# Performance work log

Hardware: AMD Instinct MI355X
Metric: run time of the kernel (lower is better)

The kernel has to match this reference:

```python
"""Two consecutive layers of a hybrid autoregressive decoder trunk with DeepNorm post-normalisation.

Layer 0 (even): one combined input projection whose columns are split between two parallel head groups:
  A = causal chunked spatial-gating MLP (gMLP style; 4 groups x 128 channels; chunks of 128 positions;
      lower-triangular 128x128 position-mixing matrix per group),
  B = HGRN2 gated linear recurrence with state expansion (4 heads, 128x128 state per head), chunkwise form.
  Outputs are concatenated over head groups and mapped by one output projection.
Layer 1 (odd): C = MoBA block-sparse attention (16 heads; key blocks of 256; top-3 fully-past blocks chosen by
  q . mean(k) plus the causal own block; selected blocks are gathered) with ALiBi distance penalties.
Every layer then: cross-attention (4 heads) into 256 memory tokens, then a SwiGLU FFN.
Every sub-layer: x <- LayerNorm(alpha * x + f(x)), alpha = (2*DEPTH)^(1/4).

Inputs : x (BATCH, SEQ, D_MODEL), mem (BATCH, 256, D_MODEL), plus weights (see setup_inputs).
Output : (BATCH, SEQ, D_MODEL).
"""
import math
import jax
import jax.numpy as jnp
from jax import lax
import numpy as np

D_MODEL = 1024
BATCH = 8
SEQ = 2048
DEPTH = 2

MEM_LEN = 256
N_EVEN = (DEPTH + 1) // 2
N_ODD = DEPTH // 2
ALPHA = (2.0 * DEPTH) ** 0.25
BETA = (8.0 * DEPTH) ** -0.25
LN_EPS = 1e-5

GMLP_WIDTH = D_MODEL // 2
GMLP_GROUPS = 4
GMLP_GDIM = GMLP_WIDTH // GMLP_GROUPS
GMLP_CHUNK = 128
HGRN_WIDTH = D_MODEL // 2
HGRN_HEADS = 4
HGRN_DK = HGRN_WIDTH // HGRN_HEADS
HGRN_CHUNK = 64
EVEN_IN_WIDTH = 2 * GMLP_WIDTH + 4 * HGRN_WIDTH

MOBA_HEADS = 16
MOBA_HDIM = D_MODEL // MOBA_HEADS
MOBA_BLOCK = 256
MOBA_TOPK = 3
MOBA_QCHUNK = 16

MEM_HEADS = 4
MEM_HDIM = D_MODEL // MEM_HEADS

D_FF = int(math.ceil(8 * D_MODEL / 3 / 256)) * 256


def layer_norm(x, g, b):
    xf = x.astype(jnp.float32)
    mu = jnp.mean(xf, axis=-1, keepdims=True)
    var = jnp.mean(jnp.square(xf - mu), axis=-1, keepdims=True)
    return ((xf - mu) * lax.rsqrt(var + LN_EPS)).astype(x.dtype) * g + b


def rms_norm(x, g):
    xf = x.astype(jnp.float32)
    return (xf * lax.rsqrt(jnp.mean(jnp.square(xf), axis=-1, keepdims=True) + LN_EPS)).astype(x.dtype) * g


def alibi_slopes(n_heads):
    return jnp.asarray(2.0 ** (-8.0 * np.arange(1, n_heads + 1) / n_heads), dtype=jnp.float32)


def spatial_gating_unit(u, v, ws, bs, ln_g, ln_b):
    bsz, t_len, _ = u.shape
    v = layer_norm(v.reshape(bsz, t_len, GMLP_GROUPS, GMLP_GDIM),
                   ln_g.reshape(GMLP_GROUPS, GMLP_GDIM), ln_b.reshape(GMLP_GROUPS, GMLP_GDIM))
    v = v.reshape(bsz, t_len // GMLP_CHUNK, GMLP_CHUNK, GMLP_GROUPS, GMLP_GDIM)
    causal = jnp.tril(jnp.ones((GMLP_CHUNK, GMLP_CHUNK), dtype=bool))
    w = jnp.where(causal[None], ws, jnp.zeros_like(ws))
    s = jnp.einsum('gts,bnsgc->bntgc', w, v) + bs.T[:, :, None]
    return u * s.reshape(bsz, t_len, GMLP_WIDTH)


def hgrn2_recurrence(q, f_logit, i, lb):
    bsz, t_len, _ = q.shape
    n_chunks = t_len // HGRN_CHUNK

    def heads(z):
        return z.astype(jnp.float32).reshape(bsz, n_chunks, HGRN_CHUNK, HGRN_HEADS, HGRN_DK).transpose(0, 3, 1, 2, 4)

    f = lb + (1.0 - lb) * jax.nn.sigmoid(f_logit.astype(jnp.float32))
    q_c, k_c, v_c = heads(q), heads(1.0 - f), heads(i)
    cum = jnp.cumsum(heads(jnp.log(f)), axis=3)
    q_dec = q_c * jnp.exp(cum)
    k_dec = k_c * jnp.exp(-cum)
    k_tail = k_c * jnp.exp(cum[..., -1:, :] - cum)
    causal = jnp.tril(jnp.ones((HGRN_CHUNK, HGRN_CHUNK), dtype=bool))
    attn = jnp.where(causal, jnp.einsum('bhntk,bhnsk->bhnts', q_dec, k_dec), 0.0)
    o_intra = jnp.einsum('bhnts,bhnsv->bhntv', attn, v_c)
    chunk_decay = jnp.exp(cum[..., -1, :])
    chunk_update = jnp.einsum('bhnsk,bhnsv->bhnkv', k_tail, v_c)

    def step(state, inp):
        dec, upd = inp
        return dec[..., None] * state + upd, state

    s0 = jnp.zeros((bsz, HGRN_HEADS, HGRN_DK, HGRN_DK), jnp.float32)
    _, s_in = lax.scan(step, s0, (jnp.moveaxis(chunk_decay, 2, 0), jnp.moveaxis(chunk_update, 2, 0)))
    s_in = jnp.moveaxis(s_in, 0, 2)
    o = o_intra + jnp.einsum('bhntk,bhnkv->bhntv', q_dec, s_in)
    return o.transpose(0, 2, 3, 1, 4).reshape(bsz, t_len, HGRN_HEADS, HGRN_DK)


def even_mixer(x, w_in, w_out, a_ws, a_bs, a_ln_g, a_ln_b, b_norm_g, lb):
    bsz, t_len, _ = x.shape
    h = x @ w_in
    cuts = [GMLP_WIDTH, 2 * GMLP_WIDTH, 2 * GMLP_WIDTH + HGRN_WIDTH,
            2 * GMLP_WIDTH + 2 * HGRN_WIDTH, 2 * GMLP_WIDTH + 3 * HGRN_WIDTH]
    a_u, a_v, b_q, b_f, b_i, b_g = jnp.split(h, cuts, axis=-1)
    y_a = spatial_gating_unit(jax.nn.gelu(a_u), jax.nn.gelu(a_v), a_ws, a_bs, a_ln_g, a_ln_b)
    o = hgrn2_recurrence(b_q, b_f, jax.nn.silu(b_i), lb)
    gate = jax.nn.silu(b_g.astype(jnp.float32)).reshape(bsz, t_len, HGRN_HEADS, HGRN_DK)
    y_b = (rms_norm(o, b_norm_g.reshape(HGRN_HEADS, HGRN_DK).astype(jnp.float32)) * gate).astype(x.dtype)
    y = jnp.concatenate([y_a, y_b.reshape(bsz, t_len, HGRN_WIDTH)], axis=-1)
    return y @ w_out


def moba_attention(x, w_qkv, w_out):
    bsz, t_len, _ = x.shape
    n_blocks = -(-t_len // MOBA_BLOCK)
    pad = n_blocks * MOBA_BLOCK - t_len
    top_k = min(MOBA_TOPK, max(n_blocks - 1, 1))
    scale = MOBA_HDIM ** -0.5
    slopes = alibi_slopes(MOBA_HEADS)[None, :, None]
    qkv = (x @ w_qkv).reshape(bsz, t_len, 3, MOBA_HEADS, MOBA_HDIM).transpose(2, 0, 3, 1, 4)
    q, k, v = qkv[0], qkv[1], qkv[2]
    pad_cfg = ((0, 0), (0, 0), (0, pad), (0, 0))
    k_blocks = jnp.pad(k, pad_cfg).reshape(bsz, MOBA_HEADS, n_blocks, MOBA_BLOCK, MOBA_HDIM)
    v_blocks = jnp.pad(v, pad_cfg).reshape(bsz, MOBA_HEADS, n_blocks, MOBA_BLOCK, MOBA_HDIM)
    k_mean = jnp.mean(k_blocks.astype(jnp.float32), axis=3)
    q_block = jnp.arange(t_len) // MOBA_BLOCK
    fully_past = jnp.arange(n_blocks)[None, :] < q_block[:, None]
    affinity = jnp.einsum('bhtd,bhnd->bhtn', q.astype(jnp.float32), k_mean)
    affinity = jnp.where(fully_past, affinity, -jnp.inf)
    _, sel = lax.top_k(affinity, top_k)
    sel_valid = sel < q_block[:, None]
    b_idx = jnp.arange(bsz)[:, None, None, None]
    h_idx = jnp.arange(MOBA_HEADS)[None, :, None, None]
    key_offsets = jnp.arange(MOBA_BLOCK)

    def query_chunk(c):
        t0 = c * MOBA_QCHUNK
        q_c = lax.dynamic_slice_in_dim(q, t0, MOBA_QCHUNK, axis=2)
        sel_c = lax.dynamic_slice_in_dim(sel, t0, MOBA_QCHUNK, axis=2)
        valid_c = lax.dynamic_slice_in_dim(sel_valid, t0, MOBA_QCHUNK, axis=2)
        own = t0 // MOBA_BLOCK
        tq = t0 + jnp.arange(MOBA_QCHUNK)
        k_sel = k_blocks[b_idx, h_idx, sel_c]
        v_sel = v_blocks[b_idx, h_idx, sel_c]
        k_own = lax.dynamic_index_in_dim(k_blocks, own, axis=2, keepdims=False)
        v_own = lax.dynamic_index_in_dim(v_blocks, own, axis=2, keepdims=False)
        dist_sel = (tq[:, None, None] - (sel_c[..., None] * MOBA_BLOCK + key_offsets)).astype(jnp.float32)
        s_sel = (jnp.einsum('bhqd,bhqjsd->bhqjs', q_c, k_sel).astype(jnp.float32) * scale
                 - slopes[..., None, None] * dist_sel)
        s_sel = jnp.where(valid_c[..., None], s_sel, -jnp.inf).reshape(bsz, MOBA_HEADS, MOBA_QCHUNK, top_k * MOBA_BLOCK)
        dist_own = (tq[:, None] - (own * MOBA_BLOCK + key_offsets)[None, :]).astype(jnp.float32)
        s_own = (jnp.einsum('bhqd,bhsd->bhqs', q_c, k_own).astype(jnp.float32) * scale
                 - slopes[..., None] * dist_own)
        s_own = jnp.where(dist_own >= 0, s_own, -jnp.inf)
        p = jax.nn.softmax(jnp.concatenate([s_sel, s_own], axis=-1), axis=-1).astype(v.dtype)
        p_sel = p[..., :top_k * MOBA_BLOCK].reshape(bsz, MOBA_HEADS, MOBA_QCHUNK, top_k, MOBA_BLOCK)
        p_own = p[..., top_k * MOBA_BLOCK:]
        return (jnp.einsum('bhqjs,bhqjsd->bhqd', p_sel, v_sel)
                + jnp.einsum('bhqs,bhsd->bhqd', p_own, v_own))

    out = lax.map(query_chunk, jnp.arange(t_len // MOBA_QCHUNK))
    out = out.transpose(1, 0, 3, 2, 4).reshape(bsz, t_len, D_MODEL)
    return out @ w_out


def memory_cross_attention(x, mem, w_q, w_kv, w_o):
    bsz, t_len, _ = x.shape
    q = (x @ w_q).reshape(bsz, t_len, MEM_HEADS, MEM_HDIM)
    kv = (mem @ w_kv).reshape(bsz, mem.shape[1], 2, MEM_HEADS, MEM_HDIM)
    s = jnp.einsum('bthd,bmhd->bhtm', q, kv[:, :, 0]).astype(jnp.float32) * (MEM_HDIM ** -0.5)
    p = jax.nn.softmax(s, axis=-1).astype(x.dtype)
    o = jnp.einsum('bhtm,bmhd->bthd', p, kv[:, :, 1]).reshape(bsz, t_len, D_MODEL)
    return o @ w_o


def swiglu_ffn(x, w_in, w_out):
    gate, up = jnp.split(x @ w_in, 2, axis=-1)
    return (jax.nn.silu(gate) * up) @ w_out


def setup_inputs(seed: int = 0) -> dict:
    key = jax.random.key(seed)
    ks = jax.random.split(key, 24)

    def nrm(k, shape, std):
        return jax.random.normal(k, shape, jnp.float32) * std

    d_inv = D_MODEL ** -0.5
    mix_w = GMLP_WIDTH + HGRN_WIDTH
    return {
        'x': nrm(ks[0], (BATCH, SEQ, D_MODEL), 1.0),
        'mem': nrm(ks[1], (BATCH, MEM_LEN, D_MODEL), 1.0),
        'ln_g': 1.0 + nrm(ks[2], (DEPTH, 3, D_MODEL), 0.02),
        'ln_b': nrm(ks[3], (DEPTH, 3, D_MODEL), 0.02),
        'x_wq': nrm(ks[4], (DEPTH, D_MODEL, D_MODEL), d_inv),
        'x_wkv': jnp.concatenate([nrm(ks[5], (DEPTH, D_MODEL, D_MODEL), d_inv),
                                  nrm(ks[6], (DEPTH, D_MODEL, D_MODEL), d_inv * BETA)], axis=-1),
        'x_wo': nrm(ks[7], (DEPTH, D_MODEL, D_MODEL), d_inv * BETA),
        'ffn_w_in': nrm(ks[8], (DEPTH, D_MODEL, 2 * D_FF), d_inv),
        'ffn_w_out': nrm(ks[9], (DEPTH, D_FF, D_MODEL), D_FF ** -0.5 * BETA),
        'ev_w_in': nrm(ks[10], (N_EVEN, D_MODEL, EVEN_IN_WIDTH), d_inv),
        'ev_w_out': nrm(ks[11], (N_EVEN, mix_w, D_MODEL), mix_w ** -0.5 * BETA),
        'a_ws': nrm(ks[12], (N_EVEN, GMLP_GROUPS, GMLP_CHUNK, GMLP_CHUNK), GMLP_CHUNK ** -0.5),
        'a_bs': 1.0 + nrm(ks[13], (N_EVEN, GMLP_GROUPS, GMLP_CHUNK), 0.1),
        'a_ln_g': 1.0 + nrm(ks[14], (N_EVEN, GMLP_WIDTH), 0.02),
        'a_ln_b': nrm(ks[15], (N_EVEN, GMLP_WIDTH), 0.02),
        'b_norm_g': 1.0 + nrm(ks[16], (N_EVEN, HGRN_WIDTH), 0.02),
        'hgrn_lb_logits': nrm(ks[17], (N_EVEN + 1, HGRN_WIDTH), 0.1),
        'od_w_qkv': jnp.concatenate([nrm(ks[18], (N_ODD, D_MODEL, 2 * D_MODEL), d_inv),
                                     nrm(ks[19], (N_ODD, D_MODEL, D_MODEL), d_inv * BETA)], axis=-1),
        'od_w_out': nrm(ks[20], (N_ODD, D_MODEL, D_MODEL), d_inv * BETA),
    }


def reference(x, mem, ln_g, ln_b, x_wq, x_wkv, x_wo, ffn_w_in, ffn_w_out, ev_w_in, ev_w_out,
              a_ws, a_bs, a_ln_g, a_ln_b, b_norm_g, hgrn_lb_logits, od_w_qkv, od_w_out):
    lb_all = jnp.cumsum(jax.nn.softmax(hgrn_lb_logits.astype(jnp.float32), axis=0), axis=0)
    for l in range(DEPTH):
        j = l // 2
        if l % 2 == 0:
            y = even_mixer(x, ev_w_in[j], ev_w_out[j], a_ws[j], a_bs[j], a_ln_g[j], a_ln_b[j],
                           b_norm_g[j], lb_all[j])
        else:
            y = moba_attention(x, od_w_qkv[j], od_w_out[j])
        x = layer_norm(ALPHA * x + y, ln_g[l, 0], ln_b[l, 0])
        x = layer_norm(ALPHA * x + memory_cross_attention(x, mem, x_wq[l], x_wkv[l], x_wo[l]),
                       ln_g[l, 1], ln_b[l, 1])
        x = layer_norm(ALPHA * x + swiglu_ffn(x, ffn_w_in[l], ffn_w_out[l]), ln_g[l, 2], ln_b[l, 2])
    return x
```

## Files before the change

### kernel.hip

```cpp
#include <hip/hip_runtime.h>
#include <hip/hip_cooperative_groups.h>
#include <cstdio>
#include <cstdint>
namespace cg = cooperative_groups;

#ifndef MULTI_LAUNCH
#define MULTI_LAUNCH 0
#endif

#ifndef PHMASK
#define PHMASK 0xFFFFFFFFu
#endif
#define EN(x) ((PHMASK >> (x)) & 1u)
#define DI __device__ __forceinline__
typedef unsigned short u16;
typedef short bf16x8 __attribute__((ext_vector_type(8)));
typedef float f32x4 __attribute__((ext_vector_type(4)));
typedef unsigned u32x4 __attribute__((ext_vector_type(4)));
typedef unsigned u32x2 __attribute__((ext_vector_type(2)));

constexpr int NT = 16384, DM = 1024, SEQ = 2048;
constexpr int DFF = 2816;
constexpr float ALPHA = 1.41421356237309515f;
constexpr float LN_EPS = 1e-5f;
constexpr int LDS_MAIN = 73728;
constexpr int LDS_BYTES = LDS_MAIN + 16;
constexpr int NPHASE = 26;

constexpr size_t MB = 1u << 20;
constexpr size_t O_WT_EVIN = 0;
constexpr size_t O_WT_EVOUT = O_WT_EVIN + 6 * MB;
constexpr size_t O_WT_WQ = O_WT_EVOUT + 2 * MB;
constexpr size_t O_WT_WKV = O_WT_WQ + 4 * MB;
constexpr size_t O_WT_WO = O_WT_WKV + 8 * MB;
constexpr size_t O_WT_FIN = O_WT_WO + 4 * MB;
constexpr size_t O_WT_FOUT = O_WT_FIN + 22 * MB;
constexpr size_t O_WT_QKV = O_WT_FOUT + 11 * MB;
constexpr size_t O_WT_ODOUT = O_WT_QKV + 6 * MB;
constexpr size_t O_XB = O_WT_ODOUT + 2 * MB;
constexpr size_t O_H = O_XB + 32 * MB;
constexpr size_t O_YM = O_H + 96 * MB;
constexpr size_t O_MEMB = O_YM + 32 * MB;
constexpr size_t O_KVK = O_MEMB + 4 * MB;
constexpr size_t O_KVV = O_KVK + 8 * MB;
constexpr size_t O_KM = O_KVV + 8 * MB;
constexpr size_t O_BAR = O_KM + MB;
constexpr size_t WS_END = O_BAR + MB;

struct Params { const float* in[19]; float* out; char* ws; int ph0, ph1; int use_cg, pad; };

DI int get_tid() { int t = threadIdx.x; asm volatile("" : "+v"(t)); return t; }
DI u16 f2bf(float x) { unsigned u = __float_as_uint(x); u += 0x7fffu + ((u >> 16) & 1u); return (u16)(u >> 16); }
DI float bf2f(u16 h) { return __uint_as_float(((unsigned)h) << 16); }
DI unsigned pack2(float a, float b) { return (unsigned)f2bf(a) | ((unsigned)f2bf(b) << 16); }
DI f32x4 mfma16(bf16x8 a, bf16x8 b, f32x4 c) { return __builtin_amdgcn_mfma_f32_16x16x32_bf16(a, b, c, 0, 0, 0); }
DI bf16x8 mk8(u32x2 lo, u32x2 hi) { u32x4 t; t.x = lo.x; t.y = lo.y; t.z = hi.x; t.w = hi.y; return __builtin_bit_cast(bf16x8, t); }
DI bf16x8 pack8(f32x4 a, f32x4 b) { u32x4 t; t.x = pack2(a[0], a[1]); t.y = pack2(a[2], a[3]); t.z = pack2(b[0], b[1]); t.w = pack2(b[2], b[3]); return __builtin_bit_cast(bf16x8, t); }
DI float gelu_tanh(float x) { float y = 0.7978845608028654f * (x + 0.044715f * x * x * x); float t = 1.f - 2.f / (1.f + __expf(2.f * y)); return 0.5f * x * (1.f + t); }
DI float sigmoidf(float x) { return 1.f / (1.f + __expf(-x)); }
DI float siluf(float x) { return x / (1.f + __expf(-x)); }


#define XB_TMO      128
#define XB_XCNT(j)  (256  + 64 * (j))
#define XB_XSUB(j)  (1280 + 64 * (j))
#define XB_XGEN(j)  (2304 + 64 * (j))
#define XB_TOP      3328
#define XB_TOPGEN   3392
#define XCD_BAR_WORDS 3456
#define XB_SPIN_CAP (1u << 18)
#define LAS __attribute__((address_space(3)))
DI unsigned xb_ld(unsigned* p) { return __hip_atomic_load(p, __ATOMIC_RELAXED, __HIP_MEMORY_SCOPE_AGENT); }
DI unsigned xb_add(unsigned* p, unsigned v) { return __hip_atomic_fetch_add(p, v, __ATOMIC_RELAXED, __HIP_MEMORY_SCOPE_AGENT); }
DI unsigned xb_xcc_id() { return (unsigned)__builtin_amdgcn_s_getreg((3 << 11) | 20) & 0xFu; }
#define XB_SPIN(cond, bar) do { unsigned _sp = 0; while (cond) { __builtin_amdgcn_s_sleep(1); \
    if ((++_sp & 255u) == 0u) { if (xb_ld(&(bar)[XB_TMO])) break; if (_sp > XB_SPIN_CAP) { atomicAdd(&(bar)[XB_TMO], 1u); break; } } } } while (0)
struct XcdBarrier { unsigned* bar; unsigned x; volatile LAS unsigned* st; };
DI XcdBarrier xcd_barrier_post(unsigned* bar, volatile LAS unsigned* st) {
    XcdBarrier b; b.bar = bar; b.x = xb_xcc_id(); b.st = st;
    if (threadIdx.x == 0) (void)xb_add(&bar[XB_XCNT(b.x)], 1u);
    return b;
}
DI void xcd_barrier_complete(unsigned* bar, unsigned x, unsigned& nloc, unsigned& nx) {
    const unsigned G = gridDim.x * gridDim.y * gridDim.z;
    unsigned sum, cnt, mine, sp = 0u;
    for (;;) {
        sum = 0u; cnt = 0u; mine = 0u;
#pragma unroll
        for (unsigned j = 0; j < 16; ++j) { const unsigned c = xb_ld(&bar[XB_XCNT(j)]); sum += c; cnt += (c > 0u) ? 1u : 0u; mine = (j == x) ? c : mine; }
        if (sum == G) break;
        __builtin_amdgcn_s_sleep(1);
        if ((++sp & 255u) == 0u) { if (xb_ld(&bar[XB_TMO])) break; if (sp > XB_SPIN_CAP) { atomicAdd(&bar[XB_TMO], 1u); break; } }
    }
    nloc = mine > 0u ? mine : 1u; nx = cnt > 0u ? cnt : 1u;
}
DI void xcd_barrier(const XcdBarrier& b) {
    asm volatile("s_waitcnt vmcnt(0)" ::: "memory");
    __syncthreads();
    if (threadIdx.x == 0) {
        unsigned* bar = b.bar;
        __builtin_amdgcn_s_waitcnt(0);
        unsigned nloc = b.st[0], nx = b.st[1];
        if (nloc == 0u) { xcd_barrier_complete(bar, b.x, nloc, nx); b.st[0] = nloc; b.st[1] = nx; }
        const unsigned old = xb_add(&bar[XB_XSUB(b.x)], 1u);
        const unsigned gen = old / nloc;
        if (old + 1u == (gen + 1u) * nloc) {
            __builtin_amdgcn_fence(__ATOMIC_RELEASE, "agent");
            asm volatile("s_waitcnt vmcnt(0)" ::: "memory");
            const unsigned og = xb_add(&bar[XB_TOP], 1u);
            const unsigned tg = og / nx;
            if (og + 1u == (tg + 1u) * nx) xb_add(&bar[XB_TOPGEN], 1u);
            else XB_SPIN(xb_ld(&bar[XB_TOPGEN]) == tg, bar);
            __builtin_amdgcn_fence(__ATOMIC_ACQUIRE, "agent");
            xb_add(&bar[XB_XGEN(b.x)], 1u);
            asm volatile("s_waitcnt vmcnt(0)" ::: "memory");
        } else {
            XB_SPIN(xb_ld(&bar[XB_XGEN(b.x)]) == gen, bar);
            __builtin_amdgcn_fence(__ATOMIC_ACQUIRE, "agent");
            asm volatile("s_waitcnt vmcnt(0)" ::: "memory");
        }
    }
    __syncthreads();
}

constexpr int LDT = 72;
DI void tile_map(int t, int nN, int GM, int& pm, int& pn) {
    const int x = t & 7, idx = t >> 3;
    const int per_group = GM * nN, g = idx / per_group, r = idx % per_group;
    pm = x + 8 * (g * GM + (r % GM)); pn = r / GM;
}

template <class Epi>
DI void gemm_tile(const u16* __restrict__ A, int lda, const u16* __restrict__ Bt, int ldb, int K, int row0, int col0, char* lds, const Epi& epi) {
    const int tid = get_tid(), lane = tid & 63, w = tid >> 6, wr = w >> 1, wc = w & 1, fr = lane & 15, fq = lane >> 4;
    u16* sA = (u16*)lds;
    u16* sB = sA + 2 * 128 * LDT;
    const int lr = tid >> 3, lc = (tid & 7) * 8;
    const u16* gA = A + (size_t)(row0 + lr) * lda + lc;
    const u16* gB = Bt + (size_t)(col0 + lr) * ldb + lc;
    u32x4 ra[4], rb[4];
    f32x4 acc[4][4];
#pragma unroll
    for (int i = 0; i < 4; ++i)
#pragma unroll
        for (int j = 0; j < 4; ++j) acc[i][j] = (f32x4){0.f, 0.f, 0.f, 0.f};
    const int nk = K >> 6;
#ifdef GREP
    for (int rep = 0; rep < GREP; ++rep) {
    if (rep) {
#pragma unroll
        for (int i = 0; i < 4; ++i)
#pragma unroll
            for (int j = 0; j < 4; ++j) acc[i][j] = acc[i][j] * 0.f;
    }
#endif
#pragma unroll
    for (int i = 0; i < 4; ++i) { ra[i] = *(const u32x4*)(gA + (size_t)i * 32 * lda); rb[i] = *(const u32x4*)(gB + (size_t)i * 32 * ldb); }
#pragma unroll
    for (int i = 0; i < 4; ++i) { *(u32x4*)(sA + (lr + i * 32) * LDT + lc) = ra[i]; *(u32x4*)(sB + (lr + i * 32) * LDT + lc) = rb[i]; }
    __syncthreads();
    for (int kt = 0; kt < nk; ++kt) {
        const int st = kt & 1;
        if (kt + 1 < nk) {
#pragma unroll
            for (int i = 0; i < 4; ++i) { ra[i] = *(const u32x4*)(gA + (size_t)i * 32 * lda + (kt + 1) * 64); rb[i] = *(const u32x4*)(gB + (size_t)i * 32 * ldb + (kt + 1) * 64); }
        }
        const u16* cA = sA + st * 128 * LDT + (wr * 64 + fr) * LDT + fq * 8;
        const u16* cB = sB + st * 128 * LDT + (wc * 64 + fr) * LDT + fq * 8;
#pragma unroll
        for (int ks = 0; ks < 2; ++ks) {
            bf16x8 a[4], b[4];
#pragma unroll
            for (int i = 0; i < 4; ++i) { a[i] = *(const bf16x8*)(cA + i * 16 * LDT + ks * 32); b[i] = *(const bf16x8*)(cB + i * 16 * LDT + ks * 32); }
#pragma unroll
            for (int i = 0; i < 4; ++i)
#pragma unroll
                for (int j = 0; j < 4; ++j) acc[i][j] = mfma16(a[i], b[j], acc[i][j]);
        }
        if (kt + 1 < nk) {
            const int s2 = st ^ 1;
#pragma unroll
            for (int i = 0; i < 4; ++i) { *(u32x4*)(sA + s2 * 128 * LDT + (lr + i * 32) * LDT + lc) = ra[i]; *(u32x4*)(sB + s2 * 128 * LDT + (lr + i * 32) * LDT + lc) = rb[i]; }
        }
        __syncthreads();
    }
#ifdef GREP
    }
#endif
    epi(acc, row0 + wr * 64, col0 + wc * 64, fr, fq);
}

#define EPI_LOOP _Pragma("unroll") for (int mi = 0; mi < 4; ++mi) _Pragma("unroll") for (int ni = 0; ni < 4; ++ni) _Pragma("unroll") for (int i = 0; i < 4; ++i)

struct EpiH0 {
    u16* H; const float* lbl;
    DI void operator()(const f32x4 (&acc)[4][4], int rb, int cb, int fr, int fq) const {
        const int region = cb >> 9;
        EPI_LOOP {
            const int row = rb + mi * 16 + fq * 4 + i, col = cb + ni * 16 + fr;
            float v = acc[mi][ni][i];
            if (region <= 1) v = gelu_tanh(v);
            else if (region == 3) { const int c = col - 1536; const float lb = 1.f / (1.f + __expf(lbl[512 + c] - lbl[c])); v = __logf(lb + (1.f - lb) * sigmoidf(v)); }
            else if (region >= 4) v = siluf(v);
            H[(size_t)row * 3072 + col] = f2bf(v);
        }
    }
};
struct EpiKV {
    u16* Kd; u16* Vt;
    DI void operator()(const f32x4 (&acc)[4][4], int rb, int cb, int fr, int fq) const {
        if (cb < 1024) {
            EPI_LOOP { const int row = rb + mi * 16 + fq * 4 + i, col = cb + ni * 16 + fr; Kd[(size_t)row * 1024 + col] = f2bf(acc[mi][ni][i]); }
        } else {
#pragma unroll
            for (int mi = 0; mi < 4; ++mi)
#pragma unroll
                for (int ni = 0; ni < 4; ++ni) {
                    const int row = rb + mi * 16 + fq * 4, c = cb - 1024 + ni * 16 + fr, b = row >> 8, m = row & 255, h = c >> 8, d = c & 255;
                    u32x2 o; o.x = pack2(acc[mi][ni][0], acc[mi][ni][1]); o.y = pack2(acc[mi][ni][2], acc[mi][ni][3]);
                    *(u32x2*)(Vt + ((size_t)((b * 4 + h) * 256 + d)) * 256 + m) = o;
                }
        }
    }
};
struct EpiZ {
    const float* res; float* out;
    DI void operator()(const f32x4 (&acc)[4][4], int rb, int cb, int fr, int fq) const {
        EPI_LOOP { const size_t o = (size_t)(rb + mi * 16 + fq * 4 + i) * 1024 + cb + ni * 16 + fr; out[o] = ALPHA * res[o] + acc[mi][ni][i]; }
    }
};
struct EpiBf {
    u16* D; int ld; float scale;
    DI void operator()(const f32x4 (&acc)[4][4], int rb, int cb, int fr, int fq) const {
        EPI_LOOP { D[(size_t)(rb + mi * 16 + fq * 4 + i) * ld + cb + ni * 16 + fr] = f2bf(acc[mi][ni][i] * scale); }
    }
};
struct EpiFFN {
    u16* Hd;
    DI void operator()(const f32x4 (&acc)[4][4], int rb, int cb, int fr, int fq) const {
        const int grp = cb >> 6;
#pragma unroll
        for (int mi = 0; mi < 4; ++mi)
#pragma unroll
            for (int ni = 0; ni < 2; ++ni)
#pragma unroll
                for (int i = 0; i < 4; ++i) {
                    const float g = acc[mi][ni][i], u = acc[mi][ni + 2][i];
                    Hd[(size_t)(rb + mi * 16 + fq * 4 + i) * DFF + grp * 32 + ni * 16 + fr] = f2bf(siluf(g) * u);
                }
    }
};
struct EpiQKV1 {
    u16* Q; u16* Kd; u16* Vt;
    DI void operator()(const f32x4 (&acc)[4][4], int rb, int cb, int fr, int fq) const {
        if (cb < 1024) {
            EPI_LOOP { Q[(size_t)(rb + mi * 16 + fq * 4 + i) * 1024 + cb + ni * 16 + fr] = f2bf(acc[mi][ni][i] * 0.125f); }
        } else if (cb < 2048) {
            EPI_LOOP { Kd[(size_t)(rb + mi * 16 + fq * 4 + i) * 1024 + cb - 1024 + ni * 16 + fr] = f2bf(acc[mi][ni][i]); }
        } else {
#pragma unroll
            for (int mi = 0; mi < 4; ++mi)
#pragma unroll
                for (int ni = 0; ni < 4; ++ni) {
                    const int row = rb + mi * 16 + fq * 4, c = cb - 2048 + ni * 16 + fr, b = row >> 11, t = row & 2047, h = c >> 6, d = c & 63;
                    u32x2 o; o.x = pack2(acc[mi][ni][0], acc[mi][ni][1]); o.y = pack2(acc[mi][ni][2], acc[mi][ni][3]);
                    *(u32x2*)(Vt + ((size_t)((b * 16 + h) * 64 + d)) * 2048 + t) = o;
                }
        }
    }
};

template <class Epi>
DI void gemm_phase(const u16* A, int lda, const u16* Bt, int ldb, int K, int nM, int nN, int GM, char* lds, const Epi& epi, int t_begin, int t_total_before) {
    (void)t_begin;
    const int ntile = nM * nN;
    for (int t = blockIdx.x; t < t_total_before + ntile; t += gridDim.x) {
        if (t < t_total_before) continue;
        int pm, pn; tile_map(t - t_total_before, nN, GM, pm, pn);
        gemm_tile(A, lda, Bt, ldb, K, pm * 128, pn * 128, lds, epi);
    }
}

DI void transpose_item(const float* __restrict__ W, int K, int N, u16* __restrict__ WT, int perm, int item, float* scr) {
    const int ntn = N >> 6, kb = item / ntn, nb = item % ntn, k0 = kb * 64, n0 = nb * 64, tid = get_tid();
    __syncthreads();
#pragma unroll
    for (int i = 0; i < 16; ++i) { const int kk = i * 4 + (tid >> 6), nn = tid & 63; scr[kk * 65 + nn] = W[(size_t)(k0 + kk) * N + n0 + nn]; }
    __syncthreads();
    const int n = tid >> 2, c = tid & 3;
    const float* s = scr + (c * 16) * 65 + n;
    u32x4 o0, o1;
    o0.x = pack2(s[0 * 65], s[1 * 65]); o0.y = pack2(s[2 * 65], s[3 * 65]); o0.z = pack2(s[4 * 65], s[5 * 65]); o0.w = pack2(s[6 * 65], s[7 * 65]);
    o1.x = pack2(s[8 * 65], s[9 * 65]); o1.y = pack2(s[10 * 65], s[11 * 65]); o1.z = pack2(s[12 * 65], s[13 * 65]); o1.w = pack2(s[14 * 65], s[15 * 65]);
    int nsrc = n0 + n, drow = nsrc;
    if (perm) { if (nsrc < DFF) drow = (nsrc >> 5) * 64 + (nsrc & 31); else { const int n2 = nsrc - DFF; drow = (n2 >> 5) * 64 + 32 + (n2 & 31); } }
    u32x4* dst = (u32x4*)(WT + (size_t)drow * K + k0 + c * 16);
    dst[0] = o0; dst[1] = o1;
}

DI void phase_prep(const Params& p, char* lds) {
    float* scr = (float*)lds;
    char* ws = p.ws;
    constexpr int T1 = 16 * 48, TS = 16 * 16, TKV = 16 * 32, TFI = 16 * 88, TFO = 44 * 16;
    constexpr int NTR = T1 + TS + 2 * TS + 2 * TKV + 2 * TS + 2 * TFI + 2 * TFO + T1 + TS;
    constexpr int NXC = NT * DM / 2048, NMC = 2048 * DM / 2048;
    for (int it = blockIdx.x; it < NTR + NXC + NMC; it += gridDim.x) {
        int r = it;
        if (r < NTR) {
            if (r < T1) { transpose_item(p.in[9], 1024, 3072, (u16*)(ws + O_WT_EVIN), 0, r, scr); continue; } r -= T1;
            if (r < TS) { transpose_item(p.in[10], 1024, 1024, (u16*)(ws + O_WT_EVOUT), 0, r, scr); continue; } r -= TS;
            if (r < 2 * TS) { const int l = r / TS; transpose_item(p.in[4] + (size_t)l * 1024 * 1024, 1024, 1024, (u16*)(ws + O_WT_WQ + l * 2 * MB), 0, r % TS, scr); continue; } r -= 2 * TS;
            if (r < 2 * TKV) { const int l = r / TKV; transpose_item(p.in[5] + (size_t)l * 1024 * 2048, 1024, 2048, (u16*)(ws + O_WT_WKV + l * 4 * MB), 0, r % TKV, scr); continue; } r -= 2 * TKV;
            if (r < 2 * TS) { const int l = r / TS; transpose_item(p.in[6] + (size_t)l * 1024 * 1024, 1024, 1024, (u16*)(ws + O_WT_WO + l * 2 * MB), 0, r % TS, scr); continue; } r -= 2 * TS;
            if (r < 2 * TFI) { const int l = r / TFI; transpose_item(p.in[7] + (size_t)l * 1024 * 5632, 1024, 5632, (u16*)(ws + O_WT_FIN + l * 11 * MB), 1, r % TFI, scr); continue; } r -= 2 * TFI;
            if (r < 2 * TFO) { const int l = r / TFO; transpose_item(p.in[8] + (size_t)l * 2816 * 1024, 2816, 1024, (u16*)(ws + O_WT_FOUT + l * (11 * MB / 2)), 0, r % TFO, scr); continue; } r -= 2 * TFO;
            if (r < T1) { transpose_item(p.in[17], 1024, 3072, (u16*)(ws + O_WT_QKV), 0, r, scr); continue; } r -= T1;
            transpose_item(p.in[18], 1024, 1024, (u16*)(ws + O_WT_ODOUT), 0, r, scr);
            continue;
        }
        r -= NTR;
        const float* src; u16* dst;
        if (r < NXC) { src = p.in[0]; dst = (u16*)(ws + O_XB); } else { r -= NXC; src = p.in[1]; dst = (u16*)(ws + O_MEMB); }
        const size_t e = (size_t)r * 2048 + get_tid() * 8;
        const f32x4 a = *(const f32x4*)(src + e), b = *(const f32x4*)(src + e + 4);
        u32x4 o; o.x = pack2(a[0], a[1]); o.y = pack2(a[2], a[3]); o.z = pack2(b[0], b[1]); o.w = pack2(b[2], b[3]);
        *(u32x4*)(dst + e) = o;
    }
}

DI void phase_ln(const float* __restrict__ g, const float* __restrict__ bta, float* xio, u16* xb) {
    const int tid = get_tid(), lane = tid & 63, gw = blockIdx.x * 4 + (tid >> 6), nw = gridDim.x * 4;
    for (int row = gw; row < NT; row += nw) {
        f32x4* xr = (f32x4*)(xio + (size_t)row * 1024);
        f32x4 v[4]; float s = 0.f;
#pragma unroll
        for (int j = 0; j < 4; ++j) { v[j] = xr[lane + 64 * j]; s += (v[j][0] + v[j][1]) + (v[j][2] + v[j][3]); }
#pragma unroll
        for (int o = 1; o < 64; o <<= 1) s += __shfl_xor(s, o);
        const float mean = s * (1.f / 1024.f); float q = 0.f;
#pragma unroll
        for (int j = 0; j < 4; ++j) { v[j] = v[j] - mean; q += (v[j][0] * v[j][0] + v[j][1] * v[j][1]) + (v[j][2] * v[j][2] + v[j][3] * v[j][3]); }
#pragma unroll
        for (int o = 1; o < 64; o <<= 1) q += __shfl_xor(q, o);
        const float rstd = rsqrtf(q * (1.f / 1024.f) + LN_EPS);
#pragma unroll
        for (int j = 0; j < 4; ++j) {
            const f32x4 gg = ((const f32x4*)g)[lane + 64 * j], bb = ((const f32x4*)bta)[lane + 64 * j];
            const f32x4 y = v[j] * rstd * gg + bb;
            xr[lane + 64 * j] = y;
            u32x2 o; o.x = pack2(y[0], y[1]); o.y = pack2(y[2], y[3]);
            ((u32x2*)(xb + (size_t)row * 1024))[lane + 64 * j] = o;
        }
    }
}

DI void gmlp_item(const Params& p, int item, char* lds) {
    const int tid = get_tid(), lane = tid & 63, w = tid >> 6, wr = w >> 1, wc = w & 1, fr = lane & 15, fq = lane >> 4;
    const int g = item & 3, n = (item >> 2) & 15, b = item >> 6;
    const u16* H = (const u16*)(p.ws + O_H);
    u16* YM = (u16*)(p.ws + O_YM);
    u16* sW = (u16*)lds; u16* sV = sW + 128 * 136;
    const size_t row_base = (size_t)b * SEQ + n * 128;
    __syncthreads();
    {
        const float* Wg = p.in[11] + (size_t)g * 128 * 128;
#pragma unroll 4
        for (int c = tid; c < 128 * 32; c += 256) {
            const int t = c >> 5, s4 = (c & 31) * 4;
            const f32x4 v = *(const f32x4*)(Wg + t * 128 + s4);
            u32x2 o; o.x = pack2(s4 + 0 <= t ? v[0] : 0.f, s4 + 1 <= t ? v[1] : 0.f); o.y = pack2(s4 + 2 <= t ? v[2] : 0.f, s4 + 3 <= t ? v[3] : 0.f);
            *(u32x2*)(sW + t * 136 + s4) = o;
        }
    }
    {
        const int r = tid >> 1, half = tid & 1;
        const u16* src = H + (row_base + r) * 3072 + 512 + g * 128 + half * 64;
        float x[64]; float s = 0.f;
#pragma unroll
        for (int j = 0; j < 8; ++j) {
            const u32x4 q = *(const u32x4*)(src + j * 8);
#pragma unroll
            for (int e = 0; e < 4; ++e) { x[j * 8 + 2 * e] = __uint_as_float(q[e] << 16); x[j * 8 + 2 * e + 1] = __uint_as_float(q[e] & 0xffff0000u); }
        }
#pragma unroll
        for (int j = 0; j < 64; ++j) s += x[j];
        s += __shfl_xor(s, 1);
        const float mean = s * (1.f / 128.f); float q2 = 0.f;
#pragma unroll
        for (int j = 0; j < 64; ++j) { x[j] -= mean; q2 += x[j] * x[j]; }
        q2 += __shfl_xor(q2, 1);
        const float rstd = rsqrtf(q2 * (1.f / 128.f) + LN_EPS);
        const float* lg = p.in[13] + g * 128 + half * 64; const float* lb = p.in[14] + g * 128 + half * 64;
#pragma unroll
        for (int j = 0; j < 64; ++j) sV[(half * 64 + j) * 136 + r] = f2bf(x[j] * rstd * lg[j] + lb[j]);
    }
    __syncthreads();
    f32x4 acc[4][4];
#pragma unroll
    for (int i = 0; i < 4; ++i)
#pragma unroll
        for (int j = 0; j < 4; ++j) acc[i][j] = (f32x4){0.f, 0.f, 0.f, 0.f};
    const u16* cA = sW + (wr * 64 + fr) * 136 + fq * 8;
    const u16* cB = sV + (wc * 64 + fr) * 136 + fq * 8;
#pragma unroll
    for (int ks = 0; ks < 4; ++ks) {
        bf16x8 a[4], bb[4];
#pragma unroll
        for (int i = 0; i < 4; ++i) { a[i] = *(const bf16x8*)(cA + i * 16 * 136 + ks * 32); bb[i] = *(const bf16x8*)(cB + i * 16 * 136 + ks * 32); }
#pragma unroll
        for (int i = 0; i < 4; ++i)
#pragma unroll
            for (int j = 0; j < 4; ++j) acc[i][j] = mfma16(a[i], bb[j], acc[i][j]);
    }
    const float* bs = p.in[12] + g * 128;
#pragma unroll
    for (int mi = 0; mi < 4; ++mi)
#pragma unroll
        for (int i = 0; i < 4; ++i) {
            const int t = wr * 64 + mi * 16 + fq * 4 + i; const float bt = bs[t];
#pragma unroll
            for (int ni = 0; ni < 4; ++ni) {
                const int c = wc * 64 + ni * 16 + fr;
                const float u = bf2f(H[(row_base + t) * 3072 + g * 128 + c]);
                YM[(row_base + t) * 1024 + g * 128 + c] = f2bf(u * (acc[mi][ni][i] + bt));
            }
        }
}

template <int ROWS, int COLS, int LD>
DI void stage_tile(u16* s, const u16* g, int ld) {
    constexpr int CPR = COLS / 8, TOT = ROWS * CPR;
    const int tid = get_tid();
#pragma unroll
    for (int c0 = 0; c0 < TOT; c0 += 256) { const int c = c0 + tid, r = c / CPR, cc = (c % CPR) * 8; *(u32x4*)(s + r * LD + cc) = *(const u32x4*)(g + (size_t)r * ld + cc); }
}

DI void hgrn_prep_cum(const u16* src, int th, int ch, float* sTot, float (&cum)[32], float& total) {
    float run = 0.f;
#pragma unroll
    for (int j = 0; j < 32; ++j) { run += bf2f(src[(size_t)j * 3072 + 1536]); cum[j] = run; }
    sTot[th * 128 + ch] = run;
    __syncthreads();
    const float t0 = sTot[ch], t1 = sTot[128 + ch], off = th ? t0 : 0.f;
    total = t0 + t1;
#pragma unroll
    for (int j = 0; j < 32; ++j) cum[j] += off;
}

DI void hgrnA_item(const Params& p, int item, char* lds) {
    const int tid = get_tid(), lane = tid & 63, w = tid >> 6, fr = lane & 15, fq = lane >> 4;
    const int n = item & 31, bh = item >> 5, h = bh & 3, b = bh >> 2;
    const u16* H = (const u16*)(p.ws + O_H);
    u16* YM = (u16*)(p.ws + O_YM);
    float* U = p.out + (size_t)item * 16384;
    float* DEC = (float*)(p.ws + O_KM + 512 * 1024) + (size_t)item * 128;
    u16* sQ = (u16*)lds;
    u16* sKd = sQ + 64 * 136;
    u16* sKt = sKd + 64 * 136;
    u16* sI = sKt + 128 * 72;
    float* sTot = (float*)(sI + 128 * 72);
    u16* sAt = sKd;
    const int ch = tid & 127, th = tid >> 7;
    const size_t row_base = (size_t)b * SEQ + n * 64;
    __syncthreads();
    {
        const u16* src = H + (row_base + th * 32) * 3072 + h * 128 + ch;
        float cum[32]; float total;
        hgrn_prep_cum(src, th, ch, sTot, cum, total);
        if (th == 0) DEC[ch] = __expf(total);
        float prev = th ? sTot[ch] : 0.f;
#pragma unroll
        for (int j8 = 0; j8 < 4; ++j8) {
            unsigned kt[4], iv[4];
#pragma unroll
            for (int jj = 0; jj < 8; ++jj) {
                const int j = j8 * 8 + jj;
                const float c = cum[j], lf = c - prev; prev = c;
                const float q = bf2f(src[(size_t)j * 3072 + 1024]);
                const unsigned ivv = src[(size_t)j * 3072 + 2048];
                const float kc = 1.f - __expf(lf);
                sQ[(th * 32 + j) * 136 + ch] = f2bf(q * __expf(c));
                sKd[(th * 32 + j) * 136 + ch] = f2bf(kc * __expf(-c));
                const unsigned ktv = f2bf(kc * __expf(total - c));
                if (jj & 1) { kt[jj >> 1] |= ktv << 16; iv[jj >> 1] |= ivv << 16; } else { kt[jj >> 1] = ktv; iv[jj >> 1] = ivv; }
            }
            *(u32x4*)(sKt + ch * 72 + th * 32 + j8 * 8) = (u32x4){kt[0], kt[1], kt[2], kt[3]};
            *(u32x4*)(sI + ch * 72 + th * 32 + j8 * 8) = (u32x4){iv[0], iv[1], iv[2], iv[3]};
        }
    }
    __syncthreads();
    f32x4 at[4];
#pragma unroll
    for (int nt = 0; nt < 4; ++nt) at[nt] = (f32x4){0.f, 0.f, 0.f, 0.f};
#pragma unroll
    for (int ks = 0; ks < 4; ++ks) {
        const bf16x8 a = *(const bf16x8*)(sQ + (16 * w + fr) * 136 + ks * 32 + fq * 8);
#pragma unroll
        for (int nt = 0; nt < 4; ++nt) { const bf16x8 bb = *(const bf16x8*)(sKd + (nt * 16 + fr) * 136 + ks * 32 + fq * 8); at[nt] = mfma16(a, bb, at[nt]); }
    }
    __syncthreads();
#pragma unroll
    for (int nt = 0; nt < 4; ++nt)
#pragma unroll
        for (int i = 0; i < 4; ++i) { const int t = 16 * w + fq * 4 + i, s = nt * 16 + fr; sAt[t * 72 + s] = f2bf(s <= t ? at[nt][i] : 0.f); }
    __syncthreads();
    {
        f32x4 oacc[4][2];
#pragma unroll
        for (int mt = 0; mt < 4; ++mt) { oacc[mt][0] = (f32x4){0.f, 0.f, 0.f, 0.f}; oacc[mt][1] = (f32x4){0.f, 0.f, 0.f, 0.f}; }
#pragma unroll
        for (int ks = 0; ks < 2; ++ks) {
            bf16x8 bb[2];
#pragma unroll
            for (int nt = 0; nt < 2; ++nt) bb[nt] = *(const bf16x8*)(sI + (32 * w + nt * 16 + fr) * 72 + ks * 32 + fq * 8);
#pragma unroll
            for (int mt = 0; mt < 4; ++mt) {
                const bf16x8 a = *(const bf16x8*)(sAt + (mt * 16 + fr) * 72 + ks * 32 + fq * 8);
                oacc[mt][0] = mfma16(a, bb[0], oacc[mt][0]); oacc[mt][1] = mfma16(a, bb[1], oacc[mt][1]);
            }
        }
#pragma unroll
        for (int mt = 0; mt < 4; ++mt)
#pragma unroll
            for (int nt = 0; nt < 2; ++nt)
#pragma unroll
                for (int i = 0; i < 4; ++i)
                    YM[(row_base + mt * 16 + fq * 4 + i) * 1024 + 512 + h * 128 + 32 * w + nt * 16 + fr] = f2bf(oacc[mt][nt][i]);
    }
    {
        f32x4 u[2][8];
#pragma unroll
        for (int mt = 0; mt < 2; ++mt)
#pragma unroll
            for (int nt = 0; nt < 8; ++nt) u[mt][nt] = (f32x4){0.f, 0.f, 0.f, 0.f};
#pragma unroll
        for (int ks = 0; ks < 2; ++ks) {
            bf16x8 a[2];
#pragma unroll
            for (int mt = 0; mt < 2; ++mt) a[mt] = *(const bf16x8*)(sI + (32 * w + mt * 16 + fr) * 72 + ks * 32 + fq * 8);
#pragma unroll
            for (int nt = 0; nt < 8; ++nt) {
                const bf16x8 bb = *(const bf16x8*)(sKt + (nt * 16 + fr) * 72 + ks * 32 + fq * 8);
                u[0][nt] = mfma16(a[0], bb, u[0][nt]); u[1][nt] = mfma16(a[1], bb, u[1][nt]);
            }
        }
#pragma unroll
        for (int mt = 0; mt < 2; ++mt)
#pragma unroll
            for (int nt = 0; nt < 8; ++nt)
#pragma unroll
                for (int i = 0; i < 4; ++i) U[(32 * w + mt * 16 + fq * 4 + i) * 128 + nt * 16 + fr] = u[mt][nt][i];
    }
}

DI void hgrn_scan(const Params& p) {
    const int tid = get_tid();
    const float* U = p.out;
    const float* DEC = (const float*)(p.ws + O_KM + 512 * 1024);
    u16* ST = (u16*)(p.ws + O_XB);
    for (int idx = blockIdx.x * 256 + tid; idx < 32 * 4096; idx += gridDim.x * 256) {
        const int bh = idx >> 12, e4 = (idx & 4095) * 4, k = e4 & 127;
        f32x4 s = (f32x4){0.f, 0.f, 0.f, 0.f};
#pragma unroll 8
        for (int n = 0; n < 32; ++n) {
            const size_t item = (size_t)bh * 32 + n;
            const f32x4 u = *(const f32x4*)(U + item * 16384 + e4);
            const f32x4 d = *(const f32x4*)(DEC + item * 128 + k);
            u32x2 o; o.x = pack2(s[0], s[1]); o.y = pack2(s[2], s[3]);
            *(u32x2*)(ST + item * 16384 + e4) = o;
            s = d * s + u;
        }
    }
}

DI void hgrnC_item(const Params& p, int item, char* lds) {
    const int tid = get_tid(), lane = tid & 63, w = tid >> 6, fr = lane & 15, fq = lane >> 4;
    const int n = item & 31, bh = item >> 5, h = bh & 3, b = bh >> 2;
    const u16* H = (const u16*)(p.ws + O_H);
    u16* YM = (u16*)(p.ws + O_YM);
    const u16* ST = (const u16*)(p.ws + O_XB) + (size_t)item * 16384;
    u16* sQ = (u16*)lds;
    u16* sS = sQ + 64 * 136;
    float* sTot = (float*)(sS + 128 * 136);
    float* sSsq = sTot + 256;
    const float* gn = p.in[15] + h * 128;
    const int ch = tid & 127, th = tid >> 7;
    const size_t row_base = (size_t)b * SEQ + n * 64;
    __syncthreads();
    stage_tile<128, 128, 136>(sS, ST, 128);
    {
        const u16* src = H + (row_base + th * 32) * 3072 + h * 128 + ch;
        float cum[32]; float total;
        hgrn_prep_cum(src, th, ch, sTot, cum, total);
#pragma unroll
        for (int j = 0; j < 32; ++j) sQ[(th * 32 + j) * 136 + ch] = f2bf(bf2f(src[(size_t)j * 3072 + 1024]) * __expf(cum[j]));
    }
    __syncthreads();
    f32x4 oacc[4][2];
#pragma unroll
    for (int mt = 0; mt < 4; ++mt) { oacc[mt][0] = (f32x4){0.f, 0.f, 0.f, 0.f}; oacc[mt][1] = (f32x4){0.f, 0.f, 0.f, 0.f}; }
#pragma unroll
    for (int ks = 0; ks < 4; ++ks) {
        bf16x8 bb[2];
#pragma unroll
        for (int nt = 0; nt < 2; ++nt) bb[nt] = *(const bf16x8*)(sS + (32 * w + nt * 16 + fr) * 136 + ks * 32 + fq * 8);
#pragma unroll
        for (int mt = 0; mt < 4; ++mt) {
            const bf16x8 a = *(const bf16x8*)(sQ + (mt * 16 + fr) * 136 + ks * 32 + fq * 8);
            oacc[mt][0] = mfma16(a, bb[0], oacc[mt][0]); oacc[mt][1] = mfma16(a, bb[1], oacc[mt][1]);
        }
    }
#pragma unroll
    for (int mt = 0; mt < 4; ++mt)
#pragma unroll
        for (int i = 0; i < 4; ++i) {
#pragma unroll
            for (int nt = 0; nt < 2; ++nt) oacc[mt][nt][i] += bf2f(YM[(row_base + mt * 16 + fq * 4 + i) * 1024 + 512 + h * 128 + 32 * w + nt * 16 + fr]);
            float q = oacc[mt][0][i] * oacc[mt][0][i] + oacc[mt][1][i] * oacc[mt][1][i];
            q += __shfl_xor(q, 1); q += __shfl_xor(q, 2); q += __shfl_xor(q, 4); q += __shfl_xor(q, 8);
            if (fr == 0) sSsq[w * 64 + mt * 16 + fq * 4 + i] = q;
        }
    __syncthreads();
#pragma unroll
    for (int mt = 0; mt < 4; ++mt)
#pragma unroll
        for (int i = 0; i < 4; ++i) {
            const int t = mt * 16 + fq * 4 + i;
            const float tot = (sSsq[t] + sSsq[64 + t]) + (sSsq[128 + t] + sSsq[192 + t]);
            const float r = rsqrtf(tot * (1.f / 128.f) + LN_EPS);
#pragma unroll
            for (int nt = 0; nt < 2; ++nt) {
                const int v = 32 * w + nt * 16 + fr;
                const float gate = bf2f(H[(row_base + t) * 3072 + 2560 + h * 128 + v]);
                YM[(row_base + t) * 1024 + 512 + h * 128 + v] = f2bf(oacc[mt][nt][i] * r * gn[v] * gate);
            }
        }
}

template <int NDC, class MaskF>
DI void attn_keytile(const u16* Kg, int ldk, const u16* Vtg, int ldv, const bf16x8 (&bq)[NDC * 2], f32x4 (&oacc)[NDC * 4], float& m, float& l,
                     u16* sK, u16* sV, const MaskF& maskf, int fr, int fq) {
    f32x4 sacc[8];
#pragma unroll
    for (int i = 0; i < 8; ++i) sacc[i] = (f32x4){0.f, 0.f, 0.f, 0.f};
#pragma unroll
    for (int dc = 0; dc < NDC; ++dc) {
        __syncthreads();
        stage_tile<128, 64, 72>(sK, Kg + dc * 64, ldk);
        __syncthreads();
#pragma unroll
        for (int ks = 0; ks < 2; ++ks)
#pragma unroll
            for (int mt = 0; mt < 8; ++mt) { const bf16x8 a = *(const bf16x8*)(sK + (mt * 16 + fr) * 72 + ks * 32 + fq * 8); sacc[mt] = mfma16(a, bq[dc * 2 + ks], sacc[mt]); }
    }
    float mx = -1e30f;
#pragma unroll
    for (int mt = 0; mt < 8; ++mt)
#pragma unroll
        for (int i = 0; i < 4; ++i) { const float s = maskf(sacc[mt][i], mt * 16 + fq * 4 + i); sacc[mt][i] = s; mx = fmaxf(mx, s); }
    mx = fmaxf(mx, __shfl_xor(mx, 16)); mx = fmaxf(mx, __shfl_xor(mx, 32));
    const float mnew = fmaxf(m, mx), corr = __expf(m - mnew);
    l *= corr;
#pragma unroll
    for (int i = 0; i < NDC * 4; ++i) oacc[i] = oacc[i] * corr;
    float ps = 0.f;
#pragma unroll
    for (int mt = 0; mt < 8; ++mt)
#pragma unroll
        for (int i = 0; i < 4; ++i) { const float pe = __expf(sacc[mt][i] - mnew); ps += pe; sacc[mt][i] = pe; }
    l += ps; m = mnew;
    bf16x8 pb[4];
#pragma unroll
    for (int s = 0; s < 4; ++s) pb[s] = pack8(sacc[2 * s], sacc[2 * s + 1]);
#pragma unroll
    for (int dc = 0; dc < NDC; ++dc) {
        __syncthreads();
        stage_tile<64, 128, 136>(sV, Vtg + (size_t)dc * 64 * ldv, ldv);
        __syncthreads();
#pragma unroll
        for (int s = 0; s < 4; ++s)
#pragma unroll
            for (int mt = 0; mt < 4; ++mt) {
                const u16* va = sV + (mt * 16 + fr) * 136 + 32 * s + fq * 4;
                const bf16x8 a = mk8(*(const u32x2*)va, *(const u32x2*)(va + 16));
                oacc[dc * 4 + mt] = mfma16(a, pb[s], oacc[dc * 4 + mt]);
            }
    }
}

struct MaskNone { DI float operator()(float s, int) const { return s; } };
struct MaskMoba {
    int key0, tq, qblk; unsigned sel; float slope;
    DI float operator()(float s, int key) const {
        const int tk = key0 + key, j = key0 >> 8;
        const bool ok = (j < qblk) ? ((sel >> j) & 1u) : (tk <= tq);
        return ok ? s - slope * (float)(tq - tk) : -1e30f;
    }
};

DI void cross_item(const Params& p, int l, int item, char* lds) {
    const int tid = get_tid(), lane = tid & 63, w = tid >> 6, fr = lane & 15, fq = lane >> 4;
    const int qt = item & 31, h = (item >> 5) & 3, b = item >> 7;
    const u16* Q = (const u16*)(p.ws + O_H);
    const u16* Kd = (const u16*)(p.ws + O_KVK + l * 4 * MB);
    const u16* Vt = (const u16*)(p.ws + O_KVV + l * 4 * MB);
    u16* O = (u16*)(p.ws + O_YM);
    u16* sK = (u16*)lds; u16* sV = sK + 128 * 72;
    const size_t qrow = (size_t)b * SEQ + qt * 64 + w * 16 + fr;
    bf16x8 bq[8];
#pragma unroll
    for (int i = 0; i < 8; ++i) bq[i] = *(const bf16x8*)(Q + qrow * 1024 + h * 256 + i * 32 + fq * 8);
    f32x4 oacc[16];
#pragma unroll
    for (int i = 0; i < 16; ++i) oacc[i] = (f32x4){0.f, 0.f, 0.f, 0.f};
    float m = -1e30f, lsum = 0.f;
    MaskNone mk;
    for (int kt = 0; kt < 2; ++kt)
        attn_keytile<4>(Kd + ((size_t)b * 256 + kt * 128) * 1024 + h * 256, 1024, Vt + ((size_t)(b * 4 + h) * 256) * 256 + kt * 128, 256, bq, oacc, m, lsum, sK, sV, mk, fr, fq);
    lsum += __shfl_xor(lsum, 16); lsum += __shfl_xor(lsum, 32);
    const float inv = 1.f / lsum;
#pragma unroll
    for (int i = 0; i < 16; ++i) {
        u32x2 o; o.x = pack2(oacc[i][0] * inv, oacc[i][1] * inv); o.y = pack2(oacc[i][2] * inv, oacc[i][3] * inv);
        *(u32x2*)(O + qrow * 1024 + h * 256 + i * 16 + fq * 4) = o;
    }
}

DI void moba_item(const Params& p, int item, char* lds) {
    const int tid = get_tid(), lane = tid & 63, w = tid >> 6, fr = lane & 15, fq = lane >> 4;
    const int qt = 31 - (item >> 7), bh = item & 127, h = bh & 15, b = bh >> 4;
    const u16* Q = (const u16*)(p.ws + O_H);
    const u16* Kd = (const u16*)(p.ws + O_H + 32 * MB);
    const u16* Vt = (const u16*)(p.ws + O_H + 64 * MB);
    const float* KM = (const float*)(p.ws + O_KM);
    u16* O = (u16*)(p.ws + O_YM);
    u16* sK = (u16*)lds; u16* sV = sK + 128 * 72;
    const int q0 = qt * 64, qblk = q0 >> 8, tq = q0 + w * 16 + fr;
    const size_t qrow = (size_t)b * SEQ + tq;
    bf16x8 bq[2];
#pragma unroll
    for (int i = 0; i < 2; ++i) bq[i] = *(const bf16x8*)(Q + qrow * 1024 + h * 64 + i * 32 + fq * 8);
    unsigned sel = 0;
    if (qblk > 0) {
        float aff[8];
#pragma unroll
        for (int j = 0; j < 8; ++j) aff[j] = 0.f;
        const u16* qp = Q + qrow * 1024 + h * 64;
        const float* km = KM + (size_t)bh * 8 * 64;
#pragma unroll
        for (int d8 = 0; d8 < 8; ++d8) {
            const u32x4 qv = *(const u32x4*)(qp + d8 * 8);
            float qf[8];
#pragma unroll
            for (int e = 0; e < 4; ++e) { qf[2 * e] = __uint_as_float(qv[e] << 16); qf[2 * e + 1] = __uint_as_float(qv[e] & 0xffff0000u); }
#pragma unroll
            for (int j = 0; j < 7; ++j)
                if (j < qblk) {
#pragma unroll
                    for (int e = 0; e < 8; ++e) aff[j] += qf[e] * km[j * 64 + d8 * 8 + e];
                }
        }
#pragma unroll
        for (int j = 0; j < 7; ++j) {
            int rank = 0;
#pragma unroll
            for (int j2 = 0; j2 < 7; ++j2) if (j2 < qblk && j2 != j && (aff[j2] > aff[j] || (aff[j2] == aff[j] && j2 < j))) ++rank;
            if (j < qblk && rank < 3) sel |= 1u << j;
        }
    }
    f32x4 oacc[4];
#pragma unroll
    for (int i = 0; i < 4; ++i) oacc[i] = (f32x4){0.f, 0.f, 0.f, 0.f};
    float m = -1e30f, lsum = 0.f;
    MaskMoba mk; mk.tq = tq; mk.qblk = qblk; mk.sel = sel; mk.slope = exp2f(-0.5f * (float)(h + 1));
    for (int kt = q0 >> 7; kt >= 0; --kt) {
        mk.key0 = kt * 128;
        attn_keytile<1>(Kd + ((size_t)b * SEQ + kt * 128) * 1024 + h * 64, 1024, Vt + ((size_t)(b * 16 + h) * 64) * 2048 + kt * 128, 2048, bq, oacc, m, lsum, sK, sV, mk, fr, fq);
    }
    lsum += __shfl_xor(lsum, 16); lsum += __shfl_xor(lsum, 32);
    const float inv = 1.f / lsum;
#pragma unroll
    for (int i = 0; i < 4; ++i) {
        u32x2 o; o.x = pack2(oacc[i][0] * inv, oacc[i][1] * inv); o.y = pack2(oacc[i][2] * inv, oacc[i][3] * inv);
        *(u32x2*)(O + qrow * 1024 + h * 64 + i * 16 + fq * 4) = o;
    }
}

DI void kmean_item(const Params& p, int item, char* lds) {
    const int tid = get_tid(), d = tid & 63, part = tid >> 6;
    const int j = item & 7, bh = item >> 3, h = bh & 15, b = bh >> 4;
    const u16* Kd = (const u16*)(p.ws + O_H + 32 * MB) + ((size_t)b * SEQ + j * 256 + part * 64) * 1024 + h * 64 + d;
    float* red = (float*)lds;
    float s = 0.f;
#pragma unroll 8
    for (int i = 0; i < 64; ++i) s += bf2f(Kd[(size_t)i * 1024]);
    __syncthreads();
    red[part * 64 + d] = s;
    __syncthreads();
    if (part == 0) ((float*)(p.ws + O_KM))[(size_t)item * 64 + d] = ((red[d] + red[64 + d]) + (red[128 + d] + red[192 + d])) * (1.f / 256.f);
}

__global__ void __launch_bounds__(256, 2) mega(Params p) {
    extern __shared__ __attribute__((aligned(16))) char lds[];
    cg::grid_group grid = cg::this_grid();
    char* ws = p.ws;
    volatile LAS unsigned* xst = (volatile LAS unsigned*)(lds + LDS_MAIN);
    if (threadIdx.x == 0) { xst[0] = 0u; xst[1] = 0u; xst[2] = 0u; xst[3] = 0u; }
    __syncthreads();
    const XcdBarrier xb = xcd_barrier_post((unsigned*)(ws + O_BAR), xst);
    u16* XB = (u16*)(ws + O_XB); u16* Hb = (u16*)(ws + O_H); u16* YM = (u16*)(ws + O_YM);
    for (int pi = p.ph0; pi < p.ph1; ++pi) {
        const int ph = pi < 3 ? pi : (pi < 5 ? 21 + pi : pi - 2);
        const int l = (ph >= 12 && ph < 24) ? 1 : 0;
#ifdef DUPMASK
        for (int rep = 0; rep < (((DUPMASK >> ph) & 1u) ? 2 : 1); ++rep)
#endif
        switch (ph) {
        case 0: if (EN(0)) phase_prep(p, lds); break;
        case 1: {
            EpiH0 e0; e0.H = Hb; e0.lbl = p.in[16];
            gemm_phase(XB, 1024, (const u16*)(ws + O_WT_EVIN), 1024, 1024, 128, 24, 8, lds, e0, 0, 0);
            for (int l2 = 0; l2 < 2; ++l2) {
                EpiKV ek; ek.Kd = (u16*)(ws + O_KVK + l2 * 4 * MB); ek.Vt = (u16*)(ws + O_KVV + l2 * 4 * MB);
                gemm_phase((const u16*)(ws + O_MEMB), 1024, (const u16*)(ws + O_WT_WKV + l2 * 4 * MB), 1024, 1024, 16, 16, 2, lds, ek, 0, 3072 + l2 * 256);
            }
        } break;
        case 2: { for (int it = blockIdx.x; it < 1024 + 512; it += gridDim.x) { if (it < 1024) hgrnA_item(p, it, lds); else gmlp_item(p, it - 1024, lds); } } break;
        case 24: hgrn_scan(p); break;
        case 25: { for (int it = blockIdx.x; it < 1024; it += gridDim.x) hgrnC_item(p, it, lds); } break;
        case 3: { EpiZ e; e.res = p.in[0]; e.out = p.out; gemm_phase(YM, 1024, (const u16*)(ws + O_WT_EVOUT), 1024, 1024, 128, 8, 8, lds, e, 0, 0); } break;
        case 4: case 8: case 11: case 16: case 20: case 23: {
            const int k = (ph == 4 || ph == 16) ? 0 : ((ph == 8 || ph == 20) ? 1 : 2);
            phase_ln(p.in[2] + (l * 3 + k) * 1024, p.in[3] + (l * 3 + k) * 1024, p.out, XB);
        } break;
        case 5: case 17: { EpiBf e; e.D = Hb; e.ld = 1024; e.scale = 0.0625f; gemm_phase(XB, 1024, (const u16*)(ws + O_WT_WQ + l * 2 * MB), 1024, 1024, 128, 8, 8, lds, e, 0, 0); } break;
        case 6: case 18: { for (int it = blockIdx.x; it < 1024; it += gridDim.x) if (EN(6)) cross_item(p, l, it, lds); } break;
        case 7: case 19: { EpiZ e; e.res = p.out; e.out = p.out; gemm_phase(YM, 1024, (const u16*)(ws + O_WT_WO + l * 2 * MB), 1024, 1024, 128, 8, 8, lds, e, 0, 0); } break;
        case 9: case 21: { EpiFFN e; e.Hd = Hb; gemm_phase(XB, 1024, (const u16*)(ws + O_WT_FIN + l * 11 * MB), 1024, 1024, 128, 44, 8, lds, e, 0, 0); } break;
        case 10: case 22: { EpiZ e; e.res = p.out; e.out = p.out; gemm_phase(Hb, DFF, (const u16*)(ws + O_WT_FOUT + l * (11 * MB / 2)), DFF, DFF, 128, 8, 8, lds, e, 0, 0); } break;
        case 12: { EpiQKV1 e; e.Q = Hb; e.Kd = (u16*)(ws + O_H + 32 * MB); e.Vt = (u16*)(ws + O_H + 64 * MB); gemm_phase(XB, 1024, (const u16*)(ws + O_WT_QKV), 1024, 1024, 128, 24, 8, lds, e, 0, 0); } break;
        case 13: { for (int it = blockIdx.x; it < 1024; it += gridDim.x) kmean_item(p, it, lds); } break;
        case 14: { for (int it = blockIdx.x; it < 4096; it += gridDim.x) if (EN(14)) moba_item(p, it, lds); } break;
        case 15: { EpiZ e; e.res = p.out; e.out = p.out; gemm_phase(YM, 1024, (const u16*)(ws + O_WT_ODOUT), 1024, 1024, 128, 8, 8, lds, e, 0, 0); } break;
        default: break;
        }
        if (pi + 1 < p.ph1) { if (p.use_cg) grid.sync(); else xcd_barrier(xb); }
    }
}

extern "C" void kernel_launch(void* const* d_in, const int* in_sizes, int n_in, void* d_out, int out_size, void* d_ws, size_t ws_size, hipStream_t stream) {
    static int grid = 0;
    if (grid == 0) {
        if (n_in != 19 || ws_size < WS_END) { fprintf(stderr, "kernel_launch: unexpected n_in %d / ws %zu (need %zu)\n", n_in, ws_size, (size_t)WS_END); grid = -1; return; }
        int dev = 0, cus = 0, per_cu = 0;
        hipGetDevice(&dev);
        hipDeviceGetAttribute(&cus, hipDeviceAttributeMultiprocessorCount, dev);
        if (hipFuncSetAttribute((const void*)mega, hipFuncAttributeMaxDynamicSharedMemorySize, LDS_BYTES) != hipSuccess) { fprintf(stderr, "hipFuncSetAttribute failed\n"); grid = -1; return; }
        if (hipOccupancyMaxActiveBlocksPerMultiprocessor(&per_cu, (const void*)mega, 256, LDS_BYTES) != hipSuccess || per_cu < 1) { fprintf(stderr, "occupancy query failed\n"); grid = -1; return; }
        if (per_cu > 2) per_cu = 2;
        grid = cus * per_cu;
        grid -= grid % 8;
        fprintf(stderr, "kernel_launch: grid %d (cus %d per_cu %d)\n", grid, cus, per_cu);
    }
    if (grid < 0) return;
    Params p{};
    for (int i = 0; i < 19; ++i) p.in[i] = (const float*)d_in[i];
    p.out = (float*)d_out; p.ws = (char*)d_ws;
#if MULTI_LAUNCH
    for (int ph = 0; ph < NPHASE; ++ph) {
        p.ph0 = ph; p.ph1 = ph + 1;
        hipLaunchKernelGGL(mega, dim3(grid), dim3(256), LDS_BYTES, stream, p);
    }
#else
    p.ph0 = 0; p.ph1 = NPHASE; p.use_cg = 0;
    if (hipMemsetAsync((char*)d_ws + O_BAR, 0, XCD_BAR_WORDS * 4, stream) != hipSuccess) { fprintf(stderr, "memset failed\n"); return; }
    void* args[] = {&p};
    hipError_t e = hipLaunchCooperativeKernel((void*)mega, dim3(grid), dim3(256), args, LDS_BYTES, stream);
    if (e != hipSuccess) fprintf(stderr, "cooperative launch failed: %s (grid %d)\n", hipGetErrorString(e), grid);
#endif
}
```

Measured before the change: 2.777 ms.

## Replace GEMM core with 256x256 direct-to-LDS pipelined tiles and 512-thread blocks

```diff
diff --git a/kernel.hip b/kernel.hip
--- a/kernel.hip
+++ b/kernel.hip
@@ -24,7 +24,7 @@
 constexpr float ALPHA = 1.41421356237309515f;
 constexpr float LN_EPS = 1e-5f;
 constexpr int LDS_MAIN = 73728;
-constexpr int LDS_BYTES = LDS_MAIN + 16;
+constexpr int LDS_BYTES = 2 * LDS_MAIN + 16;
 constexpr int NPHASE = 26;
 
 constexpr size_t MB = 1u << 20;
@@ -45,11 +45,13 @@
 constexpr size_t O_KVV = O_KVK + 8 * MB;
 constexpr size_t O_KM = O_KVV + 8 * MB;
 constexpr size_t O_BAR = O_KM + MB;
-constexpr size_t WS_END = O_BAR + MB;
+constexpr size_t O_VRAW = O_BAR + MB;
+constexpr size_t WS_END = O_VRAW + 8 * MB;
 
 struct Params { const float* in[19]; float* out; char* ws; int ph0, ph1; int use_cg, pad; };
 
-DI int get_tid() { int t = threadIdx.x; asm volatile("" : "+v"(t)); return t; }
+DI int get_tid8() { int t = threadIdx.x; asm volatile("" : "+v"(t)); return t; }
+DI int get_tid() { int t = threadIdx.x & 255; asm volatile("" : "+v"(t)); return t; }
 DI u16 f2bf(float x) { unsigned u = __float_as_uint(x); u += 0x7fffu + ((u >> 16) & 1u); return (u16)(u >> 16); }
 DI float bf2f(u16 h) { return __uint_as_float(((unsigned)h) << 16); }
 DI unsigned pack2(float a, float b) { return (unsigned)f2bf(a) | ((unsigned)f2bf(b) << 16); }
@@ -123,162 +125,225 @@
     __syncthreads();
 }
 
-constexpr int LDT = 72;
-DI void tile_map(int t, int nN, int GM, int& pm, int& pn) {
-    const int x = t & 7, idx = t >> 3;
-    const int per_group = GM * nN, g = idx / per_group, r = idx % per_group;
-    pm = x + 8 * (g * GM + (r % GM)); pn = r / GM;
-}
-
-template <class Epi>
-DI void gemm_tile(const u16* __restrict__ A, int lda, const u16* __restrict__ Bt, int ldb, int K, int row0, int col0, char* lds, const Epi& epi) {
-    const int tid = get_tid(), lane = tid & 63, w = tid >> 6, wr = w >> 1, wc = w & 1, fr = lane & 15, fq = lane >> 4;
-    u16* sA = (u16*)lds;
-    u16* sB = sA + 2 * 128 * LDT;
-    const int lr = tid >> 3, lc = (tid & 7) * 8;
-    const u16* gA = A + (size_t)(row0 + lr) * lda + lc;
-    const u16* gB = Bt + (size_t)(col0 + lr) * ldb + lc;
-    u32x4 ra[4], rb[4];
-    f32x4 acc[4][4];
-#pragma unroll
-    for (int i = 0; i < 4; ++i)
-#pragma unroll
-        for (int j = 0; j < 4; ++j) acc[i][j] = (f32x4){0.f, 0.f, 0.f, 0.f};
-    const int nk = K >> 6;
-#ifdef GREP
-    for (int rep = 0; rep < GREP; ++rep) {
-    if (rep) {
-#pragma unroll
-        for (int i = 0; i < 4; ++i)
-#pragma unroll
-            for (int j = 0; j < 4; ++j) acc[i][j] = acc[i][j] * 0.f;
-    }
-#endif
-#pragma unroll
-    for (int i = 0; i < 4; ++i) { ra[i] = *(const u32x4*)(gA + (size_t)i * 32 * lda); rb[i] = *(const u32x4*)(gB + (size_t)i * 32 * ldb); }
-#pragma unroll
-    for (int i = 0; i < 4; ++i) { *(u32x4*)(sA + (lr + i * 32) * LDT + lc) = ra[i]; *(u32x4*)(sB + (lr + i * 32) * LDT + lc) = rb[i]; }
-    __syncthreads();
-    for (int kt = 0; kt < nk; ++kt) {
-        const int st = kt & 1;
-        if (kt + 1 < nk) {
-#pragma unroll
-            for (int i = 0; i < 4; ++i) { ra[i] = *(const u32x4*)(gA + (size_t)i * 32 * lda + (kt + 1) * 64); rb[i] = *(const u32x4*)(gB + (size_t)i * 32 * ldb + (kt + 1) * 64); }
-        }
-        const u16* cA = sA + st * 128 * LDT + (wr * 64 + fr) * LDT + fq * 8;
-        const u16* cB = sB + st * 128 * LDT + (wc * 64 + fr) * LDT + fq * 8;
-#pragma unroll
-        for (int ks = 0; ks < 2; ++ks) {
-            bf16x8 a[4], b[4];
-#pragma unroll
-            for (int i = 0; i < 4; ++i) { a[i] = *(const bf16x8*)(cA + i * 16 * LDT + ks * 32); b[i] = *(const bf16x8*)(cB + i * 16 * LDT + ks * 32); }
-#pragma unroll
-            for (int i = 0; i < 4; ++i)
-#pragma unroll
-                for (int j = 0; j < 4; ++j) acc[i][j] = mfma16(a[i], b[j], acc[i][j]);
-        }
-        if (kt + 1 < nk) {
-            const int s2 = st ^ 1;
-#pragma unroll
-            for (int i = 0; i < 4; ++i) { *(u32x4*)(sA + s2 * 128 * LDT + (lr + i * 32) * LDT + lc) = ra[i]; *(u32x4*)(sB + s2 * 128 * LDT + (lr + i * 32) * LDT + lc) = rb[i]; }
-        }
-        __syncthreads();
-    }
-#ifdef GREP
-    }
-#endif
-    epi(acc, row0 + wr * 64, col0 + wc * 64, fr, fq);
-}
-
-#define EPI_LOOP _Pragma("unroll") for (int mi = 0; mi < 4; ++mi) _Pragma("unroll") for (int ni = 0; ni < 4; ++ni) _Pragma("unroll") for (int i = 0; i < 4; ++i)
-
+namespace pg8 {
+#define PG8_LAS __attribute__((address_space(3)))
+typedef unsigned short bf16_t;
+typedef short bf16x8 __attribute__((ext_vector_type(8)));
+typedef float f32x4 __attribute__((ext_vector_type(4)));
+typedef unsigned u32x4 __attribute__((ext_vector_type(4)));
+constexpr int BM = 256, BK = 64, HALF = 128, HTB = HALF * BK * 2  , STAGE_BYTES = 8 * HTB, NXCD = 8, WGM = 8;
+
+__host__ __device__ __forceinline__ int lds_byte(int r, int c) { const int st = (r >> 4) * 2 + (c >> 5), rr = r & 15, cc = c & 31, ob = rr * 64 + cc * 2; return st * 1024 + (ob ^ (((ob >> 9) & 1) << 5)); }
+__host__ __device__ __forceinline__ void stage_rc(int b, int& R, int& C) { const int st = b / 1024, sb = b % 1024, swz = sb ^ (((sb >> 9) & 1) << 5); R = (st >> 1) * 16 + swz / 64; C = (st & 1) * 32 + (swz % 64) / 2; }
+__host__ __device__ __forceinline__ int perm32(int rho) { const int n = rho >> 4, i = rho & 15; return 8 * (i >> 2) + 4 * n + (i & 3); }
+
+struct Unit { int pm, pn; };
+struct Gemm { const bf16_t* A; const bf16_t* Bt; int M, N, K; };
+
+struct StaticOrder {
+    int nM, nN, nwg, G, c;
+    __host__ __device__ void init(int M, int N, int G_, int c_) { nM = M / BM; nN = N / BM; nwg = nM * nN; G = G_; c = c_; }
+    __host__ __device__ bool next(int i, Unit& u) const {
+        const long L = (long)i * G + c; if (L >= nwg) return false;
+        int wgid = (int)L; { const int q = nwg / NXCD, r = nwg % NXCD, xcd = wgid % NXCD, off = wgid / NXCD; wgid = (xcd < r ? xcd * (q + 1) : r * (q + 1) + (xcd - r) * q) + off; }
+        const int nig = WGM * nN, gid = wgid / nig, fm = gid * WGM, gsz = (nM - fm) < WGM ? (nM - fm) : WGM;
+        u.pm = fm + ((wgid % nig) % gsz); u.pn = (wgid % nig) / gsz; return true;
+    }
+    __device__ __forceinline__ void a_ready(const Unit&) const {}
+    __device__ __forceinline__ void done(const Unit&) const {}
+};
+
+template <class Epi, class Sched, bool ALIGN_EPI = false, bool SP2 = false>
+__device__ __forceinline__ void gemm_phase(PG8_LAS unsigned char* lds, const Gemm g, const Sched& S, const Epi& E) {
+    int tid_ = threadIdx.x; asm volatile("" : "+v"(tid_)); const int tid = tid_, wid = __builtin_amdgcn_readfirstlane(tid >> 6), lane = tid & 63, wr = wid >> 2, wc = wid & 3, fr = lane & 15, fq = lane >> 4;
+    const int K = g.K, nt = K / BK;
+    unsigned voffA[2], voffB[2];
+#pragma unroll
+    for (int i = 0; i < 2; ++i) { int R, C; stage_rc(tid * 16 + i * 8192, R, C); const int Rb = Epi::PERM ? ((R & ~31) + perm32(R & 31)) : R;
+        voffA[i] = (unsigned)(R * K + C) * 2u; voffB[i] = (unsigned)(Rb * K + C) * 2u; }
+    const size_t kstep = (size_t)(BK * 2);
+    const size_t hstep = (size_t)HALF * K * 2;
+    const size_t tstep = 2 * hstep;
+    const unsigned ldsw = (unsigned)wid * 1024u;
+    const int aoff = lds_byte(wr * 64 + fr, fq * 8), boff = lds_byte(wc * 32 + fr, fq * 8);
+#define PG8_SA(b, h) (((b) * 2 + (h)) * HTB)
+#define PG8_SB(b, h) ((4 + (b) * 2 + (h)) * HTB)
+#define PG8_STAGE(bufoff, gbase, voff) do { _Pragma("unroll") for (int _i = 0; _i < 2; ++_i) \
+        __builtin_amdgcn_global_load_lds((const unsigned*)((const char*)(gbase) + (voff)[_i]), (PG8_LAS unsigned*)(lds + (bufoff) + ldsw + _i * 8192), 16, 0, 0); } while (0)
+#define PG8_LDA(dst, b, h) do { _Pragma("unroll") for (int m = 0; m < 4; ++m) _Pragma("unroll") for (int k = 0; k < 2; ++k) dst[m][k] = *(const PG8_LAS bf16x8*)(lds + PG8_SA(b, h) + aoff + m * 2048 + k * 1024); } while (0)
+#define PG8_LDB(dst, b, h) do { _Pragma("unroll") for (int n = 0; n < 2; ++n) _Pragma("unroll") for (int k = 0; k < 2; ++k) dst[n][k] = *(const PG8_LAS bf16x8*)(lds + PG8_SB(b, h) + boff + n * 2048 + k * 1024); } while (0)
+#define PG8_MMA(ai, bj, At, Bt) do { __builtin_amdgcn_s_setprio(1); _Pragma("unroll") for (int m = 0; m < 4; ++m) _Pragma("unroll") for (int n = 0; n < 2; ++n) _Pragma("unroll") for (int k = 0; k < 2; ++k) \
+        acc[ai][bj][m][n] = __builtin_amdgcn_mfma_f32_16x16x32_bf16(Bt[n][k], At[m][k], acc[ai][bj][m][n], 0, 0, 0); __builtin_amdgcn_s_setprio(0); } while (0)
+#define PG8_WAIT_V(n) asm volatile("s_waitcnt vmcnt(" #n ")" ::: "memory")
+#define PG8_WAIT_L(n) asm volatile("s_waitcnt lgkmcnt(" #n ")" ::: "memory")
+#define PG8_BAR __builtin_amdgcn_s_barrier()
+#define PG8_SCHED __builtin_amdgcn_sched_barrier(0)
+    Unit cur, nxt; int ui = 0;
+    if (!S.next(0, cur)) return;
+    f32x4 acc[2][2][4][2];
+#pragma unroll
+    for (int a = 0; a < 2; ++a)
+#pragma unroll
+        for (int b = 0; b < 2; ++b)
+#pragma unroll
+            for (int m = 0; m < 4; ++m)
+#pragma unroll
+                for (int n = 0; n < 2; ++n) acc[a][b][m][n] = (f32x4){0.f, 0.f, 0.f, 0.f};
+    bf16x8 At[4][2], B0[2][2], B1[2][2];
+    const char* cA = (const char*)g.A + (size_t)cur.pm * tstep; const char* cB = (const char*)g.Bt + (size_t)cur.pn * tstep;
+    S.a_ready(cur);
+    if constexpr (SP2) {
+        PG8_STAGE(PG8_SB(0, 0), cB, voffB); PG8_STAGE(PG8_SB(0, 1), cB + hstep, voffB); PG8_STAGE(PG8_SA(0, 0), cA, voffA); PG8_STAGE(PG8_SA(0, 1), cA + hstep, voffA);
+        if (wr == 1) PG8_BAR;
+        PG8_WAIT_V(2); PG8_BAR;
+        PG8_STAGE(PG8_SB(1, 0), cB + kstep, voffB); PG8_STAGE(PG8_SA(1, 0), cA + kstep, voffA); PG8_STAGE(PG8_SB(1, 1), cB + hstep + kstep, voffB);
+        PG8_WAIT_V(6); PG8_BAR;
+    } else {
+        PG8_STAGE(PG8_SB(0, 0), cB, voffB); PG8_STAGE(PG8_SA(0, 0), cA, voffA); PG8_STAGE(PG8_SB(0, 1), cB + hstep, voffB); PG8_STAGE(PG8_SA(0, 1), cA + hstep, voffA);
+        if (wr == 1) PG8_BAR;
+        PG8_WAIT_V(4); PG8_BAR;
+        PG8_STAGE(PG8_SB(1, 0), cB + kstep, voffB); PG8_STAGE(PG8_SA(1, 0), cA + kstep, voffA); PG8_STAGE(PG8_SB(1, 1), cB + hstep + kstep, voffB);
+        PG8_WAIT_V(6); PG8_BAR;
+    }
+    for (;;) {
+        const bool has_next = S.next(ui + 1, nxt);
+        const char* nA = has_next ? (const char*)g.A + (size_t)nxt.pm * tstep : cA; const char* nB = has_next ? (const char*)g.Bt + (size_t)nxt.pn * tstep : cB;
+        for (int t = 0; t < nt; t += 2) {
+            const bool last = (t == nt - 2);
+            const char* a1 = cA + (size_t)(t + 1) * kstep;
+            const char* a2 = last ? nA : cA + (size_t)(t + 2) * kstep; const char* b2 = last ? nB : cB + (size_t)(t + 2) * kstep;
+            const char* a3 = a2 + kstep; const char* b3 = b2 + kstep;
+            if (last && has_next) S.a_ready(nxt);
+            if constexpr (SP2) {
+            PG8_LDB(B0, 0, 0); PG8_LDB(B1, 0, 1); PG8_SCHED; PG8_LDA(At, 0, 0); PG8_STAGE(PG8_SA(1, 1), a1 + hstep, voffA);
+            PG8_WAIT_V(8); PG8_WAIT_L(0); PG8_BAR; PG8_MMA(0, 0, At, B0); PG8_MMA(0, 1, At, B1); PG8_BAR; PG8_SCHED;
+            PG8_LDA(At, 0, 1); PG8_STAGE(PG8_SB(0, 0), b2, voffB); PG8_STAGE(PG8_SB(0, 1), b2 + hstep, voffB); PG8_STAGE(PG8_SA(0, 0), a2, voffA);
+            PG8_WAIT_V(8); PG8_WAIT_L(0); PG8_BAR; PG8_MMA(1, 0, At, B0); PG8_MMA(1, 1, At, B1); PG8_BAR; PG8_SCHED;
+            PG8_LDB(B0, 1, 0); PG8_LDB(B1, 1, 1); PG8_SCHED; PG8_LDA(At, 1, 0); PG8_STAGE(PG8_SA(0, 1), a2 + hstep, voffA);
+            PG8_WAIT_V(8); PG8_WAIT_L(0); PG8_BAR; PG8_MMA(0, 0, At, B0); PG8_MMA(0, 1, At, B1); PG8_BAR; PG8_SCHED;
+            PG8_LDA(At, 1, 1); PG8_STAGE(PG8_SB(1, 0), b3, voffB); PG8_STAGE(PG8_SB(1, 1), b3 + hstep, voffB); PG8_STAGE(PG8_SA(1, 0), a3, voffA);
+            PG8_WAIT_V(8); PG8_WAIT_L(0); PG8_BAR; PG8_MMA(1, 0, At, B0); PG8_MMA(1, 1, At, B1); PG8_BAR; PG8_SCHED;
+            } else {
+            PG8_LDB(B0, 0, 0); PG8_SCHED; PG8_LDA(At, 0, 0); PG8_STAGE(PG8_SA(1, 1), a1 + hstep, voffA);
+            PG8_WAIT_L(8); PG8_BAR; PG8_WAIT_L(0); PG8_MMA(0, 0, At, B0); PG8_BAR; PG8_SCHED;
+            PG8_LDB(B1, 0, 1); PG8_STAGE(PG8_SB(0, 0), b2, voffB);
+            PG8_BAR; PG8_WAIT_L(0); PG8_MMA(0, 1, At, B1); PG8_BAR;
+            PG8_LDA(At, 0, 1); PG8_STAGE(PG8_SA(0, 0), a2, voffA);
+            PG8_BAR; PG8_WAIT_L(0); PG8_MMA(1, 0, At, B0); PG8_BAR; PG8_SCHED;
+            PG8_STAGE(PG8_SB(0, 1), b2 + hstep, voffB);
+            PG8_WAIT_V(6); PG8_BAR; PG8_MMA(1, 1, At, B1); PG8_BAR;
+            PG8_LDB(B0, 1, 0); PG8_SCHED; PG8_LDA(At, 1, 0); PG8_STAGE(PG8_SA(0, 1), a2 + hstep, voffA);
+            PG8_WAIT_L(8); PG8_BAR; PG8_WAIT_L(0); PG8_MMA(0, 0, At, B0); PG8_BAR; PG8_SCHED;
+            PG8_LDB(B1, 1, 1); PG8_STAGE(PG8_SB(1, 0), b3, voffB);
+            PG8_BAR; PG8_WAIT_L(0); PG8_MMA(0, 1, At, B1); PG8_BAR;
+            PG8_LDA(At, 1, 1); PG8_STAGE(PG8_SA(1, 0), a3, voffA);
+            PG8_BAR; PG8_WAIT_L(0); PG8_MMA(1, 0, At, B0); PG8_BAR; PG8_SCHED;
+            PG8_STAGE(PG8_SB(1, 1), b3 + hstep, voffB);
+            PG8_WAIT_V(6); PG8_BAR; PG8_MMA(1, 1, At, B1); PG8_BAR;
+            }
+        }
+        if constexpr (ALIGN_EPI) { if (wr == 0) PG8_BAR; }
+        if constexpr (!Epi::AFTER_DRAIN) { E(acc, cur, wr, wc, fr, fq); S.done(cur); }
+        if (!has_next) break;
+#pragma unroll
+        for (int a = 0; a < 2; ++a)
+#pragma unroll
+            for (int b = 0; b < 2; ++b)
+#pragma unroll
+                for (int m = 0; m < 4; ++m)
+#pragma unroll
+                    for (int n = 0; n < 2; ++n) acc[a][b][m][n] = (f32x4){0.f, 0.f, 0.f, 0.f};
+        cur = nxt; cA = nA; cB = nB; ++ui;
+        if constexpr (ALIGN_EPI) { if (wr == 1) PG8_BAR; }
+    }
+    PG8_WAIT_V(0);
+    if constexpr (!ALIGN_EPI) { if (wr == 0) PG8_BAR; }
+    PG8_BAR;
+    if constexpr (Epi::AFTER_DRAIN) { E.fused(acc, cur, wr, wc, fr, fq, lds, wid, lane); S.done(cur); }
+#undef PG8_SA
+#undef PG8_SB
+#undef PG8_STAGE
+#undef PG8_LDA
+#undef PG8_LDB
+#undef PG8_MMA
+#undef PG8_WAIT_V
+#undef PG8_WAIT_L
+#undef PG8_BAR
+#undef PG8_SCHED
+}
+}
+
+typedef pg8::Unit Unit;
+#define EPI8 _Pragma("unroll") for (int ai = 0; ai < 2; ++ai) _Pragma("unroll") for (int m = 0; m < 4; ++m) _Pragma("unroll") for (int bj = 0; bj < 2; ++bj)
+#define EROW (u.pm * 256 + ai * 128 + wr * 64 + m * 16 + fr)
+#define ECOL (u.pn * 256 + bj * 128 + wc * 32 + 8 * fq)
+DI u32x4 pk8(f32x4 a, f32x4 b) { u32x4 o; o.x = pack2(a[0], a[1]); o.y = pack2(a[2], a[3]); o.z = pack2(b[0], b[1]); o.w = pack2(b[2], b[3]); return o; }
+
+#define EOFF(ld) ((unsigned)EROW * (unsigned)(ld) + (unsigned)ECOL)
+#define ESB __builtin_amdgcn_sched_barrier(0)
 struct EpiH0 {
+    static constexpr bool PERM = true, AFTER_DRAIN = false;
     u16* H; const float* lbl;
-    DI void operator()(const f32x4 (&acc)[4][4], int rb, int cb, int fr, int fq) const {
-        const int region = cb >> 9;
-        EPI_LOOP {
-            const int row = rb + mi * 16 + fq * 4 + i, col = cb + ni * 16 + fr;
-            float v = acc[mi][ni][i];
-            if (region <= 1) v = gelu_tanh(v);
-            else if (region == 3) { const int c = col - 1536; const float lb = 1.f / (1.f + __expf(lbl[512 + c] - lbl[c])); v = __logf(lb + (1.f - lb) * sigmoidf(v)); }
-            else if (region >= 4) v = siluf(v);
-            H[(size_t)row * 3072 + col] = f2bf(v);
+    DI void operator()(const f32x4 (&acc)[2][2][4][2], const Unit& u, int wr, int wc, int fr, int fq) const {
+        const int region = (u.pn * 256) >> 9;
+        EPI8 {
+            const unsigned col = ECOL;
+            f32x4 v0 = acc[ai][bj][m][0], v1 = acc[ai][bj][m][1];
+            if (region <= 1) { _Pragma("unroll") for (int r = 0; r < 4; ++r) { v0[r] = gelu_tanh(v0[r]); v1[r] = gelu_tanh(v1[r]); } }
+            else if (region == 3) {
+                const f32x4 a0 = *(const f32x4*)(lbl + (col - 1536u)), a1 = *(const f32x4*)(lbl + (col - 1536u + 4u)), b0 = *(const f32x4*)(lbl + (col - 1024u)), b1 = *(const f32x4*)(lbl + (col - 1024u + 4u));
+                _Pragma("unroll") for (int r = 0; r < 4; ++r) {
+                    const float lb0 = 1.f / (1.f + __expf(b0[r] - a0[r])), lb1 = 1.f / (1.f + __expf(b1[r] - a1[r]));
+                    v0[r] = __logf(lb0 + (1.f - lb0) * sigmoidf(v0[r])); v1[r] = __logf(lb1 + (1.f - lb1) * sigmoidf(v1[r]));
+                }
+            }
+            else if (region >= 4) { _Pragma("unroll") for (int r = 0; r < 4; ++r) { v0[r] = siluf(v0[r]); v1[r] = siluf(v1[r]); } }
+            *(u32x4*)(H + EOFF(3072)) = pk8(v0, v1);
+            ESB;
         }
     }
 };
-struct EpiKV {
-    u16* Kd; u16* Vt;
-    DI void operator()(const f32x4 (&acc)[4][4], int rb, int cb, int fr, int fq) const {
-        if (cb < 1024) {
-            EPI_LOOP { const int row = rb + mi * 16 + fq * 4 + i, col = cb + ni * 16 + fr; Kd[(size_t)row * 1024 + col] = f2bf(acc[mi][ni][i]); }
-        } else {
-#pragma unroll
-            for (int mi = 0; mi < 4; ++mi)
-#pragma unroll
-                for (int ni = 0; ni < 4; ++ni) {
-                    const int row = rb + mi * 16 + fq * 4, c = cb - 1024 + ni * 16 + fr, b = row >> 8, m = row & 255, h = c >> 8, d = c & 255;
-                    u32x2 o; o.x = pack2(acc[mi][ni][0], acc[mi][ni][1]); o.y = pack2(acc[mi][ni][2], acc[mi][ni][3]);
-                    *(u32x2*)(Vt + ((size_t)((b * 4 + h) * 256 + d)) * 256 + m) = o;
-                }
-        }
+struct EpiSplit {
+    static constexpr bool PERM = true, AFTER_DRAIN = false;
+    u16* d0; u16* d1; u16* d2; u16* d3; float scale0;
+    DI void operator()(const f32x4 (&acc)[2][2][4][2], const Unit& u, int wr, int wc, int fr, int fq) const {
+        const int reg = (u.pn * 256) >> 10;
+        u16* D = reg == 0 ? d0 : (reg == 1 ? d1 : (reg == 2 ? d2 : d3));
+        const float sc = reg == 0 ? scale0 : 1.f;
+        EPI8 { *(u32x4*)(D + ((unsigned)EROW * 1024u + ((unsigned)ECOL & 1023u))) = pk8(acc[ai][bj][m][0] * sc, acc[ai][bj][m][1] * sc); ESB; }
     }
 };
 struct EpiZ {
+    static constexpr bool PERM = true, AFTER_DRAIN = false;
     const float* res; float* out;
-    DI void operator()(const f32x4 (&acc)[4][4], int rb, int cb, int fr, int fq) const {
-        EPI_LOOP { const size_t o = (size_t)(rb + mi * 16 + fq * 4 + i) * 1024 + cb + ni * 16 + fr; out[o] = ALPHA * res[o] + acc[mi][ni][i]; }
-    }
-};
-struct EpiBf {
-    u16* D; int ld; float scale;
-    DI void operator()(const f32x4 (&acc)[4][4], int rb, int cb, int fr, int fq) const {
-        EPI_LOOP { D[(size_t)(rb + mi * 16 + fq * 4 + i) * ld + cb + ni * 16 + fr] = f2bf(acc[mi][ni][i] * scale); }
+    DI void operator()(const f32x4 (&acc)[2][2][4][2], const Unit& u, int wr, int wc, int fr, int fq) const {
+        EPI8 { const unsigned o = EOFF(1024);
+            const f32x4 r0 = *(const f32x4*)(res + o), r1 = *(const f32x4*)(res + o + 4u);
+            *(f32x4*)(out + o) = r0 * ALPHA + acc[ai][bj][m][0];
+            *(f32x4*)(out + o + 4u) = r1 * ALPHA + acc[ai][bj][m][1]; ESB; }
     }
 };
 struct EpiFFN {
+    static constexpr bool PERM = true, AFTER_DRAIN = false;
     u16* Hd;
-    DI void operator()(const f32x4 (&acc)[4][4], int rb, int cb, int fr, int fq) const {
-        const int grp = cb >> 6;
-#pragma unroll
-        for (int mi = 0; mi < 4; ++mi)
-#pragma unroll
-            for (int ni = 0; ni < 2; ++ni)
-#pragma unroll
-                for (int i = 0; i < 4; ++i) {
-                    const float g = acc[mi][ni][i], u = acc[mi][ni + 2][i];
-                    Hd[(size_t)(rb + mi * 16 + fq * 4 + i) * DFF + grp * 32 + ni * 16 + fr] = f2bf(siluf(g) * u);
-                }
+    DI void operator()(const f32x4 (&acc)[2][2][4][2], const Unit& u, int wr, int wc, int fr, int fq) const {
+#pragma unroll
+        for (int ai = 0; ai < 2; ++ai)
+#pragma unroll
+            for (int m = 0; m < 4; ++m) {
+                f32x4 v0, v1;
+#pragma unroll
+                for (int r = 0; r < 4; ++r) { v0[r] = siluf(acc[ai][0][m][0][r]) * acc[ai][1][m][0][r]; v1[r] = siluf(acc[ai][0][m][1][r]) * acc[ai][1][m][1][r]; }
+                *(u32x4*)(Hd + ((unsigned)EROW * (unsigned)DFF + (unsigned)(u.pn * 128 + wc * 32 + 8 * fq))) = pk8(v0, v1);
+                ESB;
+            }
     }
 };
-struct EpiQKV1 {
-    u16* Q; u16* Kd; u16* Vt;
-    DI void operator()(const f32x4 (&acc)[4][4], int rb, int cb, int fr, int fq) const {
-        if (cb < 1024) {
-            EPI_LOOP { Q[(size_t)(rb + mi * 16 + fq * 4 + i) * 1024 + cb + ni * 16 + fr] = f2bf(acc[mi][ni][i] * 0.125f); }
-        } else if (cb < 2048) {
-            EPI_LOOP { Kd[(size_t)(rb + mi * 16 + fq * 4 + i) * 1024 + cb - 1024 + ni * 16 + fr] = f2bf(acc[mi][ni][i]); }
-        } else {
-#pragma unroll
-            for (int mi = 0; mi < 4; ++mi)
-#pragma unroll
-                for (int ni = 0; ni < 4; ++ni) {
-                    const int row = rb + mi * 16 + fq * 4, c = cb - 2048 + ni * 16 + fr, b = row >> 11, t = row & 2047, h = c >> 6, d = c & 63;
-                    u32x2 o; o.x = pack2(acc[mi][ni][0], acc[mi][ni][1]); o.y = pack2(acc[mi][ni][2], acc[mi][ni][3]);
-                    *(u32x2*)(Vt + ((size_t)((b * 16 + h) * 64 + d)) * 2048 + t) = o;
-                }
-        }
-    }
-};
-
 template <class Epi>
-DI void gemm_phase(const u16* A, int lda, const u16* Bt, int ldb, int K, int nM, int nN, int GM, char* lds, const Epi& epi, int t_begin, int t_total_before) {
-    (void)t_begin;
-    const int ntile = nM * nN;
-    for (int t = blockIdx.x; t < t_total_before + ntile; t += gridDim.x) {
-        if (t < t_total_before) continue;
-        int pm, pn; tile_map(t - t_total_before, nN, GM, pm, pn);
-        gemm_tile(A, lda, Bt, ldb, K, pm * 128, pn * 128, lds, epi);
-    }
+DI void run_gemm(char* lds, const u16* A, const u16* Bt, int M, int N, int K, const Epi& epi) {
+    pg8::Gemm g; g.A = A; g.Bt = Bt; g.M = M; g.N = N; g.K = K;
+    pg8::StaticOrder so; so.init(M, N, gridDim.x, blockIdx.x);
+    pg8::gemm_phase<Epi, pg8::StaticOrder, true, true>((PG8_LAS unsigned char*)lds, g, so, epi);
 }
 
 DI void transpose_item(const float* __restrict__ W, int K, int N, u16* __restrict__ WT, int perm, int item, float* scr) {
@@ -293,18 +358,18 @@
     o0.x = pack2(s[0 * 65], s[1 * 65]); o0.y = pack2(s[2 * 65], s[3 * 65]); o0.z = pack2(s[4 * 65], s[5 * 65]); o0.w = pack2(s[6 * 65], s[7 * 65]);
     o1.x = pack2(s[8 * 65], s[9 * 65]); o1.y = pack2(s[10 * 65], s[11 * 65]); o1.z = pack2(s[12 * 65], s[13 * 65]); o1.w = pack2(s[14 * 65], s[15 * 65]);
     int nsrc = n0 + n, drow = nsrc;
-    if (perm) { if (nsrc < DFF) drow = (nsrc >> 5) * 64 + (nsrc & 31); else { const int n2 = nsrc - DFF; drow = (n2 >> 5) * 64 + 32 + (n2 & 31); } }
+    if (perm) { if (nsrc < DFF) drow = (nsrc >> 7) * 256 + (nsrc & 127); else { const int n2 = nsrc - DFF; drow = (n2 >> 7) * 256 + 128 + (n2 & 127); } }
     u32x4* dst = (u32x4*)(WT + (size_t)drow * K + k0 + c * 16);
     dst[0] = o0; dst[1] = o1;
 }
 
-DI void phase_prep(const Params& p, char* lds) {
+DI void phase_prep(const Params& p, char* lds, int vbid, int nvb) {
     float* scr = (float*)lds;
     char* ws = p.ws;
     constexpr int T1 = 16 * 48, TS = 16 * 16, TKV = 16 * 32, TFI = 16 * 88, TFO = 44 * 16;
     constexpr int NTR = T1 + TS + 2 * TS + 2 * TKV + 2 * TS + 2 * TFI + 2 * TFO + T1 + TS;
     constexpr int NXC = NT * DM / 2048, NMC = 2048 * DM / 2048;
-    for (int it = blockIdx.x; it < NTR + NXC + NMC; it += gridDim.x) {
+    for (int it = vbid; it < NTR + NXC + NMC; it += nvb) {
         int r = it;
         if (r < NTR) {
             if (r < T1) { transpose_item(p.in[9], 1024, 3072, (u16*)(ws + O_WT_EVIN), 0, r, scr); continue; } r -= T1;
@@ -329,7 +394,7 @@
 }
 
 DI void phase_ln(const float* __restrict__ g, const float* __restrict__ bta, float* xio, u16* xb) {
-    const int tid = get_tid(), lane = tid & 63, gw = blockIdx.x * 4 + (tid >> 6), nw = gridDim.x * 4;
+    const int tid8 = get_tid8(), lane = tid8 & 63, gw = blockIdx.x * 8 + (tid8 >> 6), nw = gridDim.x * 8;
     for (int row = gw; row < NT; row += nw) {
         f32x4* xr = (f32x4*)(xio + (size_t)row * 1024);
         f32x4 v[4]; float s = 0.f;
@@ -554,11 +619,11 @@
 }
 
 DI void hgrn_scan(const Params& p) {
-    const int tid = get_tid();
+    const int tid = get_tid8();
     const float* U = p.out;
     const float* DEC = (const float*)(p.ws + O_KM + 512 * 1024);
     u16* ST = (u16*)(p.ws + O_XB);
-    for (int idx = blockIdx.x * 256 + tid; idx < 32 * 4096; idx += gridDim.x * 256) {
+    for (int idx = blockIdx.x * 512 + tid; idx < 32 * 4096; idx += gridDim.x * 512) {
         const int bh = idx >> 12, e4 = (idx & 4095) * 4, k = e4 & 127;
         f32x4 s = (f32x4){0.f, 0.f, 0.f, 0.f};
 #pragma unroll 8
@@ -800,48 +865,91 @@
     if (part == 0) ((float*)(p.ws + O_KM))[(size_t)item * 64 + d] = ((red[d] + red[64 + d]) + (red[128 + d] + red[192 + d])) * (1.f / 256.f);
 }
 
-__global__ void __launch_bounds__(256, 2) mega(Params p) {
+DI void vtrans_item(const u16* src, int src_ld, u16* dst, int dst_ld, char* lds) {
+    const int tid = get_tid();
+    u16* sT = (u16*)lds;
+    __syncthreads();
+#pragma unroll
+    for (int i = 0; i < 2; ++i) {
+        const int c = tid + i * 256, r = c >> 3, cc = (c & 7) * 8;
+        const u32x4 v = *(const u32x4*)(src + (size_t)r * src_ld + cc);
+#pragma unroll
+        for (int e = 0; e < 4; ++e) { sT[(cc + 2 * e) * 72 + r] = (u16)(v[e] & 0xffffu); sT[(cc + 2 * e + 1) * 72 + r] = (u16)(v[e] >> 16); }
+    }
+    __syncthreads();
+#pragma unroll
+    for (int i = 0; i < 2; ++i) {
+        const int c = tid + i * 256, r = c >> 3, cc = (c & 7) * 8;
+        *(u32x4*)(dst + (size_t)r * dst_ld + cc) = *(const u32x4*)(sT + r * 72 + cc);
+    }
+}
+DI void vtrans_cross(const Params& p, int item, char* lds) {
+    const int dt = item & 3, mt = (item >> 2) & 3, h = (item >> 4) & 3, b = (item >> 6) & 7, l = item >> 9;
+    const u16* src = (const u16*)(p.ws + O_VRAW + l * 4 * MB) + ((size_t)b * 256 + mt * 64) * 1024 + h * 256 + dt * 64;
+    u16* dst = (u16*)(p.ws + O_KVV + l * 4 * MB) + ((size_t)((b * 4 + h) * 256 + dt * 64)) * 256 + mt * 64;
+    vtrans_item(src, 1024, dst, 256, lds);
+}
+DI void vtrans_moba(const Params& p, int item, char* lds) {
+    const int tt = item & 31, h = (item >> 5) & 15, b = item >> 9;
+    const u16* src = (const u16*)(p.ws + O_YM) + ((size_t)b * SEQ + tt * 64) * 1024 + h * 64;
+    u16* dst = (u16*)(p.ws + O_H + 64 * MB) + ((size_t)((b * 16 + h) * 64)) * 2048 + tt * 64;
+    vtrans_item(src, 1024, dst, 2048, lds);
+}
+
+__global__ void __launch_bounds__(512, 2) mega(Params p) {
     extern __shared__ __attribute__((aligned(16))) char lds[];
     cg::grid_group grid = cg::this_grid();
     char* ws = p.ws;
-    volatile LAS unsigned* xst = (volatile LAS unsigned*)(lds + LDS_MAIN);
+    volatile LAS unsigned* xst = (volatile LAS unsigned*)(lds + 2 * LDS_MAIN);
     if (threadIdx.x == 0) { xst[0] = 0u; xst[1] = 0u; xst[2] = 0u; xst[3] = 0u; }
     __syncthreads();
     const XcdBarrier xb = xcd_barrier_post((unsigned*)(ws + O_BAR), xst);
-    u16* XB = (u16*)(ws + O_XB); u16* Hb = (u16*)(ws + O_H); u16* YM = (u16*)(ws + O_YM);
     for (int pi = p.ph0; pi < p.ph1; ++pi) {
+        int t_ = threadIdx.x; asm volatile("" : "+v"(t_));
+        ws = p.ws; asm volatile("" : "+s"(ws));
+        u16* XB = (u16*)(ws + O_XB); u16* Hb = (u16*)(ws + O_H); u16* YM = (u16*)(ws + O_YM);
+        const int vb = t_ >> 8, vbid = blockIdx.x * 2 + vb, nvb = gridDim.x * 2;
+        char* vlds = lds + vb * LDS_MAIN;
         const int ph = pi < 3 ? pi : (pi < 5 ? 21 + pi : pi - 2);
         const int l = (ph >= 12 && ph < 24) ? 1 : 0;
-#ifdef DUPMASK
-        for (int rep = 0; rep < (((DUPMASK >> ph) & 1u) ? 2 : 1); ++rep)
-#endif
+        const bool is_gemm = (ph == 1 || ph == 3 || ph == 5 || ph == 7 || ph == 9 || ph == 10 || ph == 12 || ph == 15 || ph == 17 || ph == 19 || ph == 21 || ph == 22);
+        if (is_gemm) {
+            for (int sub = 0; sub < (ph == 1 ? 2 : 1); ++sub) {
+                const u16* A = XB; const u16* Bt = nullptr; int M = NT, N = 1024, K = 1024, et = 1;
+                EpiSplit es; es.d0 = Hb; es.d1 = Hb; es.d2 = Hb; es.d3 = Hb; es.scale0 = 1.f;
+                EpiZ ez; ez.res = p.out; ez.out = p.out;
+                if (ph == 1 && sub == 0) { Bt = (const u16*)(ws + O_WT_EVIN); N = 3072; et = 0; }
+                else if (ph == 1) { A = (const u16*)(ws + O_MEMB); Bt = (const u16*)(ws + O_WT_WKV); M = 2048; N = 4096;
+                    es.d0 = (u16*)(ws + O_KVK); es.d1 = (u16*)(ws + O_VRAW); es.d2 = (u16*)(ws + O_KVK + 4 * MB); es.d3 = (u16*)(ws + O_VRAW + 4 * MB); }
+                else if (ph == 5 || ph == 17) { Bt = (const u16*)(ws + O_WT_WQ + l * 2 * MB); es.scale0 = 0.0625f; }
+                else if (ph == 12) { Bt = (const u16*)(ws + O_WT_QKV); N = 3072; es.d1 = (u16*)(ws + O_H + 32 * MB); es.d2 = YM; es.d3 = YM; es.scale0 = 0.125f; }
+                else if (ph == 9 || ph == 21) { Bt = (const u16*)(ws + O_WT_FIN + l * 11 * MB); N = 2 * DFF; et = 3; }
+                else {
+                    et = 2;
+                    const bool ffn = (ph == 10 || ph == 22);
+                    A = ffn ? Hb : YM; K = ffn ? DFF : 1024;
+                    if (ph == 3) ez.res = p.in[0];
+                    const size_t wo = (ph == 3) ? O_WT_EVOUT : (ph == 15) ? O_WT_ODOUT : ffn ? (O_WT_FOUT + l * (11 * MB / 2)) : (O_WT_WO + l * 2 * MB);
+                    Bt = (const u16*)(ws + wo);
+                }
+                if (et == 0) { EpiH0 e0; e0.H = Hb; e0.lbl = p.in[16]; run_gemm(lds, A, Bt, M, N, K, e0); }
+                else if (et == 1) run_gemm(lds, A, Bt, M, N, K, es);
+                else if (et == 2) run_gemm(lds, A, Bt, M, N, K, ez);
+                else { EpiFFN e; e.Hd = Hb; run_gemm(lds, A, Bt, M, N, K, e); }
+            }
+        } else
         switch (ph) {
-        case 0: if (EN(0)) phase_prep(p, lds); break;
-        case 1: {
-            EpiH0 e0; e0.H = Hb; e0.lbl = p.in[16];
-            gemm_phase(XB, 1024, (const u16*)(ws + O_WT_EVIN), 1024, 1024, 128, 24, 8, lds, e0, 0, 0);
-            for (int l2 = 0; l2 < 2; ++l2) {
-                EpiKV ek; ek.Kd = (u16*)(ws + O_KVK + l2 * 4 * MB); ek.Vt = (u16*)(ws + O_KVV + l2 * 4 * MB);
-                gemm_phase((const u16*)(ws + O_MEMB), 1024, (const u16*)(ws + O_WT_WKV + l2 * 4 * MB), 1024, 1024, 16, 16, 2, lds, ek, 0, 3072 + l2 * 256);
-            }
-        } break;
-        case 2: { for (int it = blockIdx.x; it < 1024 + 512; it += gridDim.x) { if (it < 1024) hgrnA_item(p, it, lds); else gmlp_item(p, it - 1024, lds); } } break;
+        case 0: phase_prep(p, vlds, vbid, nvb); break;
+        case 2: { for (int it = vbid; it < 1024 + 512 + 1024; it += nvb) { if (it < 1024) hgrnA_item(p, it, vlds); else if (it < 1536) gmlp_item(p, it - 1024, vlds); else vtrans_cross(p, it - 1536, vlds); } } break;
         case 24: hgrn_scan(p); break;
-        case 25: { for (int it = blockIdx.x; it < 1024; it += gridDim.x) hgrnC_item(p, it, lds); } break;
-        case 3: { EpiZ e; e.res = p.in[0]; e.out = p.out; gemm_phase(YM, 1024, (const u16*)(ws + O_WT_EVOUT), 1024, 1024, 128, 8, 8, lds, e, 0, 0); } break;
+        case 25: { for (int it = vbid; it < 1024; it += nvb) hgrnC_item(p, it, vlds); } break;
         case 4: case 8: case 11: case 16: case 20: case 23: {
             const int k = (ph == 4 || ph == 16) ? 0 : ((ph == 8 || ph == 20) ? 1 : 2);
             phase_ln(p.in[2] + (l * 3 + k) * 1024, p.in[3] + (l * 3 + k) * 1024, p.out, XB);
         } break;
-        case 5: case 17: { EpiBf e; e.D = Hb; e.ld = 1024; e.scale = 0.0625f; gemm_phase(XB, 1024, (const u16*)(ws + O_WT_WQ + l * 2 * MB), 1024, 1024, 128, 8, 8, lds, e, 0, 0); } break;
-        case 6: case 18: { for (int it = blockIdx.x; it < 1024; it += gridDim.x) if (EN(6)) cross_item(p, l, it, lds); } break;
-        case 7: case 19: { EpiZ e; e.res = p.out; e.out = p.out; gemm_phase(YM, 1024, (const u16*)(ws + O_WT_WO + l * 2 * MB), 1024, 1024, 128, 8, 8, lds, e, 0, 0); } break;
-        case 9: case 21: { EpiFFN e; e.Hd = Hb; gemm_phase(XB, 1024, (const u16*)(ws + O_WT_FIN + l * 11 * MB), 1024, 1024, 128, 44, 8, lds, e, 0, 0); } break;
-        case 10: case 22: { EpiZ e; e.res = p.out; e.out = p.out; gemm_phase(Hb, DFF, (const u16*)(ws + O_WT_FOUT + l * (11 * MB / 2)), DFF, DFF, 128, 8, 8, lds, e, 0, 0); } break;
-        case 12: { EpiQKV1 e; e.Q = Hb; e.Kd = (u16*)(ws + O_H + 32 * MB); e.Vt = (u16*)(ws + O_H + 64 * MB); gemm_phase(XB, 1024, (const u16*)(ws + O_WT_QKV), 1024, 1024, 128, 24, 8, lds, e, 0, 0); } break;
-        case 13: { for (int it = blockIdx.x; it < 1024; it += gridDim.x) kmean_item(p, it, lds); } break;
-        case 14: { for (int it = blockIdx.x; it < 4096; it += gridDim.x) if (EN(14)) moba_item(p, it, lds); } break;
-        case 15: { EpiZ e; e.res = p.out; e.out = p.out; gemm_phase(YM, 1024, (const u16*)(ws + O_WT_ODOUT), 1024, 1024, 128, 8, 8, lds, e, 0, 0); } break;
+        case 6: case 18: { for (int it = vbid; it < 1024; it += nvb) cross_item(p, l, it, vlds); } break;
+        case 13: { for (int it = vbid; it < 1024 + 4096; it += nvb) { if (it < 1024) kmean_item(p, it, vlds); else vtrans_moba(p, it - 1024, vlds); } } break;
+        case 14: { for (int it = vbid; it < 4096; it += nvb) moba_item(p, it, vlds); } break;
         default: break;
         }
         if (pi + 1 < p.ph1) { if (p.use_cg) grid.sync(); else xcd_barrier(xb); }
@@ -853,12 +961,11 @@
     if (grid == 0) {
         if (n_in != 19 || ws_size < WS_END) { fprintf(stderr, "kernel_launch: unexpected n_in %d / ws %zu (need %zu)\n", n_in, ws_size, (size_t)WS_END); grid = -1; return; }
         int dev = 0, cus = 0, per_cu = 0;
-        hipGetDevice(&dev);
-        hipDeviceGetAttribute(&cus, hipDeviceAttributeMultiprocessorCount, dev);
+        (void)hipGetDevice(&dev);
+        (void)hipDeviceGetAttribute(&cus, hipDeviceAttributeMultiprocessorCount, dev);
         if (hipFuncSetAttribute((const void*)mega, hipFuncAttributeMaxDynamicSharedMemorySize, LDS_BYTES) != hipSuccess) { fprintf(stderr, "hipFuncSetAttribute failed\n"); grid = -1; return; }
-        if (hipOccupancyMaxActiveBlocksPerMultiprocessor(&per_cu, (const void*)mega, 256, LDS_BYTES) != hipSuccess || per_cu < 1) { fprintf(stderr, "occupancy query failed\n"); grid = -1; return; }
-        if (per_cu > 2) per_cu = 2;
-        grid = cus * per_cu;
+        if (hipOccupancyMaxActiveBlocksPerMultiprocessor(&per_cu, (const void*)mega, 512, LDS_BYTES) != hipSuccess || per_cu < 1) { fprintf(stderr, "occupancy query failed\n"); grid = -1; return; }
+        grid = cus;
         grid -= grid % 8;
         fprintf(stderr, "kernel_launch: grid %d (cus %d per_cu %d)\n", grid, cus, per_cu);
     }
@@ -866,16 +973,9 @@
     Params p{};
     for (int i = 0; i < 19; ++i) p.in[i] = (const float*)d_in[i];
     p.out = (float*)d_out; p.ws = (char*)d_ws;
-#if MULTI_LAUNCH
-    for (int ph = 0; ph < NPHASE; ++ph) {
-        p.ph0 = ph; p.ph1 = ph + 1;
-        hipLaunchKernelGGL(mega, dim3(grid), dim3(256), LDS_BYTES, stream, p);
-    }
-#else
     p.ph0 = 0; p.ph1 = NPHASE; p.use_cg = 0;
     if (hipMemsetAsync((char*)d_ws + O_BAR, 0, XCD_BAR_WORDS * 4, stream) != hipSuccess) { fprintf(stderr, "memset failed\n"); return; }
     void* args[] = {&p};
-    hipError_t e = hipLaunchCooperativeKernel((void*)mega, dim3(grid), dim3(256), args, LDS_BYTES, stream);
+    hipError_t e = hipLaunchCooperativeKernel((void*)mega, dim3(grid), dim3(512), args, LDS_BYTES, stream);
     if (e != hipSuccess) fprintf(stderr, "cooperative launch failed: %s (grid %d)\n", hipGetErrorString(e), grid);
-#endif
-}
+}
```

Result: faster. 2.379 ms (-14.3%).
